# Performance work log

Measured on AMD Instinct MI355X. Metric: run time of the kernel, lower is better.

The kernel has to match this reference:

```python
"""Hybrid bidirectional encoder trunk (DEPTH layers) applied to two request batches that share one set of weights.

Each layer has parallel head groups over one mixing width of 1024. A single combined input projection of the
residual stream x has its columns split among three token mixers, and all of them read the same x:
  A  differential attention, 4 heads (two softmax maps per head, learned lambda, per-head RMSNorm)
  B  multi-head latent attention, 6 heads (low-rank q / kv latents, decoupled shared rotary key)
  C  dilated sliding-window attention, 6 heads in 3 (window, dilation) groups (128,1) (512,4) (2048,16);
     keys are gathered by stride and the group outputs are weighted by their softmax denominators.
The head-group outputs are concatenated and passed through one output projection. After that come a DeepNorm
post-LayerNorm, a hierarchical mixture of SwiGLU experts (top-1 group, then top-2 experts inside it) and a
second DeepNorm post-LayerNorm.

Inputs:  x_prompt (BATCH, SEQ, D_MODEL), x_sample (DEC_BATCH, DEC_SEQ, D_MODEL), and the per-layer weights
         stacked on a leading DEPTH axis.
Outputs: (y_prompt (BATCH, SEQ, D_MODEL), y_sample (DEC_BATCH, DEC_SEQ, D_MODEL)).
"""
import math
import jax
import jax.numpy as jnp
from jax import lax
import numpy as np

D_MODEL = 1024
BATCH = 16
SEQ = 2048
DEPTH = 4
DEC_BATCH = 8
DEC_SEQ = 4096

HEAD_DIM = 64
ROPE_THETA = 10000.0
Q_BLOCK = 128
LN_EPS = 1e-5
RMS_EPS = 1e-6
NEG_INF = -1e30

A_HEADS = 4
A_HALF = HEAD_DIM // 2
A_W = A_HEADS * HEAD_DIM

B_HEADS = 6
B_Q_RANK = 256
B_KV_RANK = 128
B_NOPE = 64
B_ROPE = 32
B_V = 64
B_W = B_HEADS * B_V

C_GROUPS = ((128, 1), (512, 4), (2048, 16))
C_HPG = 2
C_HEADS = C_HPG * len(C_GROUPS)
C_W = C_HEADS * HEAD_DIM

COL_A = 3 * A_W
COL_B = B_Q_RANK + B_KV_RANK + B_ROPE
COL_C = 3 * C_W
IN_COLS = COL_A + COL_B + COL_C
MIX_W = A_W + B_W + C_W

N_GROUPS = 4
EXPERTS_PER_GROUP = 8
N_EXPERTS = N_GROUPS * EXPERTS_PER_GROUP
TOP_K_INNER = 2
D_EXPERT = 512
MOE_BLOCK = 128

DN_ALPHA = (2 * DEPTH) ** 0.25
DN_BETA = (8 * DEPTH) ** -0.25


def rope_tables(seq, dim):
    inv_freq = 1.0 / (ROPE_THETA ** (jnp.arange(0, dim, 2, dtype=jnp.float32) / dim))
    ang = jnp.arange(seq, dtype=jnp.float32)[:, None] * inv_freq[None, :]
    return jnp.cos(ang), jnp.sin(ang)


def apply_rope(x, cos, sin):
    shape = (1, x.shape[1]) + (1,) * (x.ndim - 3) + (cos.shape[-1],)
    c = cos.reshape(shape).astype(x.dtype)
    s = sin.reshape(shape).astype(x.dtype)
    x1, x2 = jnp.split(x, 2, axis=-1)
    return jnp.concatenate([x1 * c - x2 * s, x1 * s + x2 * c], axis=-1)


def layer_norm(x, g, b):
    xf = x.astype(jnp.float32)
    mu = jnp.mean(xf, axis=-1, keepdims=True)
    var = jnp.mean(jnp.square(xf - mu), axis=-1, keepdims=True)
    return ((xf - mu) * lax.rsqrt(var + LN_EPS) * g.astype(jnp.float32) + b.astype(jnp.float32)).astype(x.dtype)


def rms_norm(x, g):
    xf = x.astype(jnp.float32)
    ms = jnp.mean(jnp.square(xf), axis=-1, keepdims=True)
    return (xf * lax.rsqrt(ms + RMS_EPS) * g.astype(jnp.float32)).astype(x.dtype)


def to_query_blocks(t):
    b, s = t.shape[:2]
    return jnp.moveaxis(t.reshape((b, s // Q_BLOCK, Q_BLOCK) + t.shape[2:]), 1, 0)


def from_query_blocks(o):
    o = jnp.moveaxis(o, 0, 1)
    return o.reshape((o.shape[0], o.shape[1] * o.shape[2]) + o.shape[3:])


def differential_attention(q, k, v, lam):
    q = q * (A_HALF ** -0.5)

    def block(qb):
        s = jnp.einsum('bqhcd,bkhcd->bchqk', qb, k, preferred_element_type=jnp.float32)
        p = jax.nn.softmax(s, axis=-1)
        w = (p[:, 0] - lam * p[:, 1]).astype(v.dtype)
        return jnp.einsum('bhqk,bkhd->bqhd', w, v)

    return from_query_blocks(lax.map(block, to_query_blocks(q)))


def latent_attention(q_nope, q_rope, k_nope, k_rope, v):
    scale = (B_NOPE + B_ROPE) ** -0.5

    def block(args):
        qn, qr = args
        s = (jnp.einsum('bqhd,bkhd->bhqk', qn, k_nope, preferred_element_type=jnp.float32)
             + jnp.einsum('bqhr,bkr->bhqk', qr, k_rope, preferred_element_type=jnp.float32)) * scale
        p = jax.nn.softmax(s, axis=-1).astype(v.dtype)
        return jnp.einsum('bhqk,bkhd->bqhd', p, v)

    return from_query_blocks(lax.map(block, (to_query_blocks(q_nope), to_query_blocks(q_rope))))


def dilated_window_attention(q, k, v, r, side):
    b, s_len, h, d = q.shape
    L = s_len // r
    nb = -(-L // side)
    lp = nb * side

    def to_sub(t):
        return jnp.swapaxes(t.reshape(b, L, r, h, d), 1, 2).reshape(b * r, L, h, d)

    def from_sub(t):
        rest = t.shape[2:]
        return jnp.swapaxes(t.reshape((b, r, L) + rest), 1, 2).reshape((b, s_len) + rest)

    qs = to_sub(q * (d ** -0.5))
    qs = jnp.pad(qs, ((0, 0), (0, lp - L), (0, 0), (0, 0))).reshape(b * r, nb, side, h, d)
    pad_kv = ((0, 0), (side, lp - L + side), (0, 0), (0, 0))

    def windows(t):
        tb = jnp.pad(to_sub(t), pad_kv).reshape(b * r, nb + 2, side, h, d)
        return jnp.concatenate([tb[:, :-2], tb[:, 1:-1], tb[:, 2:]], axis=2)

    kw, vw = windows(k), windows(v)
    s = jnp.einsum('bnqhd,bnkhd->bnhqk', qs, kw, preferred_element_type=jnp.float32)
    qi = jnp.arange(side)[:, None]
    kt = jnp.arange(3 * side)[None, :]
    rel = kt - side - qi
    kidx = jnp.arange(nb)[:, None, None] * side + kt[None] - side
    valid = (jnp.abs(rel) <= side)[None] & (kidx >= 0) & (kidx < L)
    s = jnp.where(valid[None, :, None], s, NEG_INF)
    lse = jax.nn.logsumexp(s, axis=-1)
    p = jnp.exp(s - lse[..., None]).astype(v.dtype)
    o = jnp.einsum('bnhqk,bnkhd->bnqhd', p, vw).reshape(b * r, lp, h, d)[:, :L]
    lse = jnp.swapaxes(lse, 2, 3).reshape(b * r, lp, h)[:, :L]
    return from_sub(o), from_sub(lse)


def dilated_mixture_attention(q, k, v):
    outs, lses = [], []
    for g, (window, dil) in enumerate(C_GROUPS):
        hs = slice(g * C_HPG, (g + 1) * C_HPG)
        o, l = dilated_window_attention(q[:, :, hs], k[:, :, hs], v[:, :, hs], dil, window // (2 * dil))
        outs.append(o)
        lses.append(l)
    alpha = jax.nn.softmax(jnp.stack(lses), axis=0)
    return jnp.concatenate([o * a[..., None].astype(o.dtype) for o, a in zip(outs, alpha)], axis=2)


def expert_dispatch(xf, eid, ew, w1, w3, w2):
    n, d = xf.shape
    a = n * TOP_K_INNER
    e_flat = eid.reshape(a).astype(jnp.int32)
    order = jnp.argsort(e_flat)
    e_sorted = e_flat[order]
    counts = jnp.bincount(e_flat, length=N_EXPERTS).astype(jnp.int32)
    padded = (counts + MOE_BLOCK - 1) // MOE_BLOCK * MOE_BLOCK
    pad_end = jnp.cumsum(padded)
    pad_start = pad_end - padded
    start = jnp.cumsum(counts) - counts
    dest = pad_start[e_sorted] + jnp.arange(a, dtype=jnp.int32) - start[e_sorted]
    n_blocks = -(-(a + N_EXPERTS * (MOE_BLOCK - 1)) // MOE_BLOCK)
    p_len = n_blocks * MOE_BLOCK
    slot_tok = jnp.full((p_len,), n, jnp.int32).at[dest].set((order // TOP_K_INNER).astype(jnp.int32))
    slot_w = jnp.zeros((p_len,), xf.dtype).at[dest].set(ew.reshape(a)[order].astype(xf.dtype))
    blk_start = jnp.arange(n_blocks, dtype=jnp.int32) * MOE_BLOCK
    blk_exp = jnp.minimum(jnp.searchsorted(pad_end, blk_start, side='right'), N_EXPERTS - 1)
    x_pad = jnp.concatenate([xf, jnp.zeros((1, d), xf.dtype)], axis=0)

    def run(args):
        tok, e = args
        xb = x_pad[tok]
        hid = jax.nn.silu(xb @ w1[e]) * (xb @ w3[e])
        return hid @ w2[e]

    yb = lax.map(run, (slot_tok.reshape(n_blocks, MOE_BLOCK), blk_exp)).reshape(p_len, d)
    y = jnp.zeros((n + 1, d), xf.dtype).at[slot_tok].add(yb * slot_w[:, None])
    return y[:n]


def hierarchical_moe(x, w_coarse, w_fine, w1, w3, w2):
    b, s, d = x.shape
    xf = x.reshape(b * s, d)
    cl = jnp.einsum('nd,dg->ng', xf, w_coarse).astype(jnp.float32)
    cp = jax.nn.softmax(cl, axis=-1)
    grp = jnp.argmax(cl, axis=-1)
    pg = jnp.take_along_axis(cp, grp[:, None], axis=1)[:, 0]
    fl = jnp.einsum('nd,gde->nge', xf, w_fine).astype(jnp.float32)
    fl = jnp.take_along_axis(fl, grp[:, None, None], axis=1)[:, 0]
    tv, ti = lax.top_k(fl, TOP_K_INNER)
    tw = jax.nn.softmax(tv, axis=-1) * pg[:, None]
    eid = grp[:, None] * EXPERTS_PER_GROUP + ti
    return expert_dispatch(xf, eid, tw, w1, w3, w2).reshape(b, s, d)


def encoder_layer(x, layer_idx, rope_a, rope_b, rope_c, w_in, lam_vecs, subln_g, q_norm_g, w_uq,
                  kv_norm_g, w_ukv, w_out, ln1_g, ln1_b, w_coarse, w_fine, w1, w3, w2, ln2_g, ln2_b):
    b, s, _ = x.shape
    h = x @ w_in
    h_a, h_b, h_c = jnp.split(h, [COL_A, COL_A + COL_B], axis=-1)

    qa, ka, va = jnp.split(h_a, 3, axis=-1)
    qa = apply_rope(qa.reshape(b, s, A_HEADS, 2, A_HALF), *rope_a)
    ka = apply_rope(ka.reshape(b, s, A_HEADS, 2, A_HALF), *rope_a)
    va = va.reshape(b, s, A_HEADS, HEAD_DIM)
    lam_init = 0.8 - 0.6 * math.exp(-0.3 * layer_idx)
    lv = lam_vecs.astype(jnp.float32)
    lam = jnp.exp(jnp.sum(lv[0] * lv[1])) - jnp.exp(jnp.sum(lv[2] * lv[3])) + lam_init
    oa = rms_norm(differential_attention(qa, ka, va, lam), subln_g) * (1.0 - lam_init)

    c_q, c_kv, k_rope = jnp.split(h_b, [B_Q_RANK, B_Q_RANK + B_KV_RANK], axis=-1)
    qb = (rms_norm(c_q, q_norm_g) @ w_uq).reshape(b, s, B_HEADS, B_NOPE + B_ROPE)
    q_nope, q_rope = jnp.split(qb, [B_NOPE], axis=-1)
    kvb = (rms_norm(c_kv, kv_norm_g) @ w_ukv).reshape(b, s, B_HEADS, B_NOPE + B_V)
    k_nope, vb = jnp.split(kvb, [B_NOPE], axis=-1)
    ob = latent_attention(q_nope, apply_rope(q_rope, *rope_b), k_nope, apply_rope(k_rope, *rope_b), vb)

    qc, kc, vc = [t.reshape(b, s, C_HEADS, HEAD_DIM) for t in jnp.split(h_c, 3, axis=-1)]
    oc = dilated_mixture_attention(apply_rope(qc, *rope_c), apply_rope(kc, *rope_c), vc)

    mix = jnp.concatenate([oa.reshape(b, s, A_W), ob.reshape(b, s, B_W), oc.reshape(b, s, C_W)], axis=-1) @ w_out
    x = layer_norm(DN_ALPHA * x + mix, ln1_g, ln1_b)
    x = layer_norm(DN_ALPHA * x + hierarchical_moe(x, w_coarse, w_fine, w1, w3, w2), ln2_g, ln2_b)
    return x


def setup_inputs(seed: int = 0) -> dict:
    key = jax.random.key(seed)
    ks = jax.random.split(key, 20)
    f32 = jnp.float32

    def nrm(k, shape, scale):
        return jax.random.normal(k, shape, f32) * scale

    in_scale = np.concatenate([
        np.ones(2 * A_W), np.full(A_W, DN_BETA),
        np.ones(COL_B),
        np.ones(2 * C_W), np.full(C_W, DN_BETA)]).astype(np.float32)
    ukv_scale = np.tile(np.concatenate([np.ones(B_NOPE), np.full(B_V, DN_BETA)]), B_HEADS).astype(np.float32)
    return {
        'x_prompt': nrm(ks[0], (BATCH, SEQ, D_MODEL), 1.0),
        'x_sample': nrm(ks[1], (DEC_BATCH, DEC_SEQ, D_MODEL), 1.0),
        'w_in': nrm(ks[2], (DEPTH, D_MODEL, IN_COLS), D_MODEL ** -0.5) * in_scale,
        'diff_lambda': nrm(ks[3], (DEPTH, 4, A_HALF), 0.1),
        'diff_subln': 1.0 + nrm(ks[4], (DEPTH, HEAD_DIM), 0.1),
        'mla_q_norm': 1.0 + nrm(ks[5], (DEPTH, B_Q_RANK), 0.1),
        'mla_w_uq': nrm(ks[6], (DEPTH, B_Q_RANK, B_HEADS * (B_NOPE + B_ROPE)), B_Q_RANK ** -0.5),
        'mla_kv_norm': 1.0 + nrm(ks[7], (DEPTH, B_KV_RANK), 0.1),
        'mla_w_ukv': nrm(ks[8], (DEPTH, B_KV_RANK, B_HEADS * (B_NOPE + B_V)), B_KV_RANK ** -0.5) * ukv_scale,
        'w_out': nrm(ks[9], (DEPTH, MIX_W, D_MODEL), MIX_W ** -0.5 * DN_BETA),
        'ln1_g': 1.0 + nrm(ks[10], (DEPTH, D_MODEL), 0.1),
        'ln1_b': nrm(ks[11], (DEPTH, D_MODEL), 0.02),
        'moe_w_coarse': nrm(ks[12], (DEPTH, D_MODEL, N_GROUPS), D_MODEL ** -0.5),
        'moe_w_fine': nrm(ks[13], (DEPTH, N_GROUPS, D_MODEL, EXPERTS_PER_GROUP), D_MODEL ** -0.5),
        'moe_w1': nrm(ks[14], (DEPTH, N_EXPERTS, D_MODEL, D_EXPERT), D_MODEL ** -0.5),
        'moe_w3': nrm(ks[15], (DEPTH, N_EXPERTS, D_MODEL, D_EXPERT), D_MODEL ** -0.5 * DN_BETA),
        'moe_w2': nrm(ks[16], (DEPTH, N_EXPERTS, D_EXPERT, D_MODEL), D_EXPERT ** -0.5 * DN_BETA),
        'ln2_g': 1.0 + nrm(ks[17], (DEPTH, D_MODEL), 0.1),
        'ln2_b': nrm(ks[18], (DEPTH, D_MODEL), 0.02),
    }


def reference(x_prompt, x_sample, w_in, diff_lambda, diff_subln, mla_q_norm, mla_w_uq, mla_kv_norm,
              mla_w_ukv, w_out, ln1_g, ln1_b, moe_w_coarse, moe_w_fine, moe_w1, moe_w3, moe_w2, ln2_g, ln2_b):
    def trunk(x):
        s = x.shape[1]
        rope_a = rope_tables(s, A_HALF)
        rope_b = rope_tables(s, B_ROPE)
        rope_c = rope_tables(s, HEAD_DIM)
        for l in range(DEPTH):
            x = encoder_layer(x, l, rope_a, rope_b, rope_c, w_in[l], diff_lambda[l], diff_subln[l],
                              mla_q_norm[l], mla_w_uq[l], mla_kv_norm[l], mla_w_ukv[l], w_out[l],
                              ln1_g[l], ln1_b[l], moe_w_coarse[l], moe_w_fine[l], moe_w1[l], moe_w3[l],
                              moe_w2[l], ln2_g[l], ln2_b[l])
        return x

    y_prompt = trunk(x_prompt)
    y_sample = trunk(x_sample)
    return (y_prompt, y_sample)
```

## Files before the change

### kernel.hip

```cpp
#include <hip/hip_runtime.h>
#include <cstdio>
#include <cstdint>

#ifndef OPT_ATTN
#define OPT_ATTN 1
#endif
#ifndef OPT_GEMM
#define OPT_GEMM 1
#endif
#ifndef MK_ONE_LAUNCH
#define MK_ONE_LAUNCH 1
#endif

#define GAS __attribute__((address_space(1)))
#define LAS __attribute__((address_space(3)))
typedef unsigned short bf16_t;
typedef short bf16x8 __attribute__((ext_vector_type(8)));
typedef float f32x4 __attribute__((ext_vector_type(4)));
typedef float f32x2 __attribute__((ext_vector_type(2)));
typedef float f32x16 __attribute__((ext_vector_type(16)));
typedef unsigned u32x4 __attribute__((ext_vector_type(4)));
typedef unsigned u32x2 __attribute__((ext_vector_type(2)));
typedef GAS unsigned gu32;
#define RLX_AGENT __ATOMIC_RELAXED, __HIP_MEMORY_SCOPE_AGENT
#define LDS_WAIT() asm volatile("s_waitcnt lgkmcnt(0)" ::: "memory")
#define VM_WAIT() asm volatile("s_waitcnt vmcnt(0)" ::: "memory")
#define MFMA32(a, b, c) __builtin_amdgcn_mfma_f32_32x32x16_bf16(a, b, c, 0, 0, 0)

__device__ __forceinline__ unsigned f2bf(float f) { unsigned u = __builtin_bit_cast(unsigned, f); return (u + 0x7fffu + ((u >> 16) & 1u)) >> 16; }
__device__ __forceinline__ unsigned pk2(float lo, float hi) { return f2bf(lo) | (f2bf(hi) << 16); }
__device__ __forceinline__ float bf2f(unsigned short b) { return __builtin_bit_cast(float, (unsigned)b << 16); }
__device__ __forceinline__ int crow(int r, int hi) { return (r & 3) + 8 * (r >> 2) + 4 * hi; }
template <int K> __device__ __forceinline__ float shx(float v) { static_assert(K < 32, "xor 32: use xsum32 / xmax32 / xpair32"); return __uint_as_float((unsigned)__builtin_amdgcn_ds_swizzle((int)__float_as_uint(v), (K << 10) | 0x1f)); }
__device__ __forceinline__ float xsum32(float v) { auto rr = __builtin_amdgcn_permlane32_swap(__float_as_uint(v), __float_as_uint(v), false, false); return __uint_as_float(rr[0]) + __uint_as_float(rr[1]); }
__device__ __forceinline__ float xmax32(float v) { auto rr = __builtin_amdgcn_permlane32_swap(__float_as_uint(v), __float_as_uint(v), false, false); return fmaxf(__uint_as_float(rr[0]), __uint_as_float(rr[1])); }
__device__ __forceinline__ float xpair32(float lo, float hi) { auto rr = __builtin_amdgcn_permlane32_swap(__float_as_uint(lo), __float_as_uint(hi), false, false); return __uint_as_float(rr[0]) + __uint_as_float(rr[1]); }
__device__ __forceinline__ float wave_sum(float v) {
    v += shx<1>(v); v += shx<2>(v); v += shx<4>(v); v += shx<8>(v); v += shx<16>(v);
    return xsum32(v);
}
__device__ __forceinline__ float fast_exp2(float x) { return __builtin_amdgcn_exp2f(x); }

constexpr int NTOK = 65536, DM = 1024, DEPTH = 4;
constexpr int NTOK_P = 32768;
constexpr int HP = 2560;
constexpr int HC_AQ = 0, HC_AK = 256, HC_AV = 512, HC_CQ_LAT = 768, HC_CKV = 1024, HC_KROPE = 1152, HC_CQ = 1280, HC_CK = 1664, HC_CV = 2048;
constexpr int QBP = 768, KVP = 768;
constexpr int MIX_A = 0, MIX_B = 256, MIX_C = 640;
constexpr int NEXP = 32, DEXP = 512;
constexpr float LOG2E = 1.4426950408889634f;
constexpr float SC_A = 0.17677669529663687f * LOG2E;
constexpr float SC_B = 0.10206207261596575f * LOG2E;
constexpr float SC_C = 0.125f * LOG2E;
constexpr float DN_ALPHA = 1.681792830507429f;
constexpr float LN_EPS = 1e-5f, RMS_EPS = 1e-6f;

constexpr size_t MiB = 1u << 20;
constexpr size_t WS_CTL = 0, CTL_ZERO_BYTES = 1 * MiB;
constexpr size_t WS_ROPE32 = 4 * MiB;
constexpr size_t WS_ROPE64 = 5 * MiB;
constexpr size_t WS_WIN = 8 * MiB;
constexpr size_t WS_WOUT = 28 * MiB;
constexpr size_t WS_WUQ = 36 * MiB;
constexpr size_t WS_WUKV = 38 * MiB;
constexpr size_t WS_W13 = 40 * MiB;
constexpr size_t WS_W2 = 104 * MiB;
constexpr size_t WS_XB = 136 * MiB;
constexpr size_t WS_H = 264 * MiB;
constexpr size_t WS_QB = 584 * MiB;
constexpr size_t WS_KVB = 680 * MiB;
constexpr size_t WS_MIX = 776 * MiB;
constexpr size_t WS_RSTD = 904 * MiB;
constexpr size_t WS_LSEC = 905 * MiB;
constexpr size_t WS_TW = 907 * MiB;
constexpr size_t WS_LIST = 908 * MiB;
constexpr size_t WS_END = 924 * MiB;
constexpr size_t WS_HID = WS_H;
constexpr size_t WS_YB = WS_H + 136 * MiB;
static_assert(WS_YB + 256 * MiB <= WS_KVB + 96 * MiB, "YB overlay");
constexpr int LIST_CAP = 131072;
constexpr int CW_TMO = 0;
constexpr int CW_CNT = 64;
constexpr int CW_BAR = 4096;

constexpr int RING_BYTES = 131072;
constexpr int MISC_OFF = RING_BYTES + 320;
constexpr int LDS_BYTES = 147456;
constexpr int NWAVES = 8, NTHREADS = 512;

#define XB_TMO      128
#define XB_XCNT(j)  (256  + 64 * (j))
#define XB_XSUB(j)  (1280 + 64 * (j))
#define XB_XGEN(j)  (2304 + 64 * (j))
#define XB_TOP      3328
#define XB_TOPGEN   3392
#define XCD_BAR_WORDS 3456
#define XB_SPIN_CAP (1u << 22)
__device__ __forceinline__ unsigned xb_ld(unsigned* p)              { return __hip_atomic_load(p, __ATOMIC_RELAXED, __HIP_MEMORY_SCOPE_AGENT); }
__device__ __forceinline__ unsigned xb_add(unsigned* p, unsigned v) { return __hip_atomic_fetch_add(p, v, __ATOMIC_RELAXED, __HIP_MEMORY_SCOPE_AGENT); }
__device__ __forceinline__ unsigned xb_xcc_id() { return (unsigned)__builtin_amdgcn_s_getreg((3 << 11) | 20) & 0xFu; }
#define XB_SPIN(cond, bar) do { unsigned _sp = 0; while (cond) { __builtin_amdgcn_s_sleep(1); \
    if ((++_sp & 255u) == 0u) { if (xb_ld(&(bar)[XB_TMO])) break; if (_sp > XB_SPIN_CAP) { atomicAdd(&(bar)[XB_TMO], 1u); break; } } } } while (0)
struct XcdBarrier { unsigned* bar; unsigned x; volatile LAS unsigned* st; };
__device__ __forceinline__ XcdBarrier xcd_barrier_post(unsigned* bar, volatile LAS unsigned* st) {
    XcdBarrier b; b.bar = bar; b.x = xb_xcc_id(); b.st = st;
    if (threadIdx.x == 0) (void)xb_add(&bar[XB_XCNT(b.x)], 1u);
    return b;
}
__device__ __forceinline__ void xcd_barrier_complete(unsigned* bar, unsigned x, unsigned& nloc, unsigned& nx) {
    const unsigned G = gridDim.x * gridDim.y * gridDim.z;
    unsigned sum, cnt, mine, sp = 0u;
    for (;;) {
        sum = 0u; cnt = 0u; mine = 0u;
#pragma unroll
        for (unsigned j = 0; j < 16; ++j) { const unsigned c = xb_ld(&bar[XB_XCNT(j)]); sum += c; cnt += (c > 0u) ? 1u : 0u; mine = (j == x) ? c : mine; }
        if (sum == G) break;
        __builtin_amdgcn_s_sleep(1);
        if ((++sp & 255u) == 0u) { if (xb_ld(&bar[XB_TMO])) break; if (sp > XB_SPIN_CAP) { atomicAdd(&bar[XB_TMO], 1u); break; } }
    }
    nloc = mine > 0u ? mine : 1u; nx = cnt > 0u ? cnt : 1u;
}
__device__ __forceinline__ void xcd_barrier(const XcdBarrier& b) {
    asm volatile("s_waitcnt vmcnt(0)" ::: "memory");
    __syncthreads();
    if (threadIdx.x == 0) {
        unsigned* bar = b.bar;
        __builtin_amdgcn_s_waitcnt(0);
        unsigned nloc = b.st[0], nx = b.st[1];
        if (nloc == 0u) { xcd_barrier_complete(bar, b.x, nloc, nx); b.st[0] = nloc; b.st[1] = nx; }
        const unsigned old = xb_add(&bar[XB_XSUB(b.x)], 1u);
        const unsigned gen = old / nloc;
        if (old + 1u == (gen + 1u) * nloc) {
            __builtin_amdgcn_fence(__ATOMIC_RELEASE, "agent");
            asm volatile("s_waitcnt vmcnt(0)" ::: "memory");
            const unsigned og = xb_add(&bar[XB_TOP], 1u);
            const unsigned tg = og / nx;
            if (og + 1u == (tg + 1u) * nx) xb_add(&bar[XB_TOPGEN], 1u);
            else XB_SPIN(xb_ld(&bar[XB_TOPGEN]) == tg, bar);
            __builtin_amdgcn_fence(__ATOMIC_ACQUIRE, "agent");
            xb_add(&bar[XB_XGEN(b.x)], 1u);
            asm volatile("s_waitcnt vmcnt(0)" ::: "memory");
        } else {
            XB_SPIN(xb_ld(&bar[XB_XGEN(b.x)]) == gen, bar);
            __builtin_amdgcn_fence(__ATOMIC_ACQUIRE, "agent");
            asm volatile("s_waitcnt vmcnt(0)" ::: "memory");
        }
    }
    __syncthreads();
}

struct Args {
    const float* x_prompt; const float* x_sample; const float* w_in; const float* diff_lambda; const float* diff_subln; const float* mla_q_norm; const float* mla_w_uq;
    const float* mla_kv_norm; const float* mla_w_ukv; const float* w_out; const float* ln1_g; const float* ln1_b; const float* moe_w_coarse; const float* moe_w_fine;
    const float* moe_w1; const float* moe_w3; const float* moe_w2; const float* ln2_g; const float* ln2_b;
    float* out; unsigned char* ws; int ph_lo, ph_hi, use_bar, pad;
};
struct Frame {
    LAS unsigned char* lds; unsigned char* ldsg;
    int tid, lane, wave, G, gw, NGW, bid;
    gu32* ctl; unsigned char* ws;
};
__device__ __forceinline__ void launder(Frame& F) {
    int wv = F.wave; asm volatile("" : "+s"(wv)); F.wave = wv;
    int t; asm volatile("v_mbcnt_lo_u32_b32 %0, -1, 0\n\tv_mbcnt_hi_u32_b32 %0, -1, %0" : "=v"(t)); F.lane = t; F.tid = wv * 64 + t;
    int b = (int)blockIdx.x; asm volatile("" : "+s"(b)); F.bid = b; F.gw = b * NWAVES + F.wave;
    unsigned char* w = F.ws; asm volatile("" : "+s"(w)); F.ws = w; F.ctl = (gu32*)(w + WS_CTL);
}
struct SeqInfo { int base, len, pos; };
__device__ __forceinline__ SeqInfo seqinfo(int m) { SeqInfo s; if (m < NTOK_P) { s.base = m & ~2047; s.len = 2048; } else { s.base = m & ~4095; s.len = 4096; } s.pos = m - s.base; return s; }

template <class ColMap>
__device__ __forceinline__ void transpose_item(const float* W, int N, bf16_t* WT, int ldd, LAS float* scr, int k0, int n0, const ColMap& cm, const float* kscale, int lane) {
    const int sc = cm(n0 + (lane & 31));
#pragma unroll 8
    for (int i = 0; i < 32; ++i) { const int kk = 2 * i + (lane >> 5); float v = 0.f; if (sc >= 0) { v = W[(size_t)(k0 + kk) * N + sc]; if (kscale) v *= kscale[k0 + kk]; } scr[kk * 33 + (lane & 31)] = v; }
    LDS_WAIT(); asm volatile("" ::: "memory");
    const int c = lane & 7;
#pragma unroll
    for (int j = 0; j < 4; ++j) { const int n = (lane >> 3) + 8 * j; const LAS float* s = scr + (8 * c) * 33 + n;
        u32x4 o; o.x = pk2(s[0 * 33], s[1 * 33]); o.y = pk2(s[2 * 33], s[3 * 33]); o.z = pk2(s[4 * 33], s[5 * 33]); o.w = pk2(s[6 * 33], s[7 * 33]);
        *(u32x4*)(WT + (size_t)(n0 + n) * ldd + k0 + 8 * c) = o; }
    LDS_WAIT(); asm volatile("" ::: "memory");
}
__device__ __forceinline__ void transpose_item_v4(const float* Wsrc, int N, bf16_t* WTdst, int ldd, LAS float* scr, int lane) {
    const int c4 = (lane & 7) * 4, kr = lane >> 3;
    f32x4 t[8];
#pragma unroll
    for (int i = 0; i < 8; ++i) t[i] = *(const f32x4*)(Wsrc + (size_t)(i * 8 + kr) * N + c4);
#pragma unroll
    for (int i = 0; i < 8; ++i) { const int kk = i * 8 + kr; scr[(c4 + 0) * 65 + kk] = t[i].x; scr[(c4 + 1) * 65 + kk] = t[i].y; scr[(c4 + 2) * 65 + kk] = t[i].z; scr[(c4 + 3) * 65 + kk] = t[i].w; }
    LDS_WAIT(); asm volatile("" ::: "memory");
    const int c = lane & 7;
#pragma unroll
    for (int j = 0; j < 4; ++j) { const int n = (lane >> 3) + 8 * j; const LAS float* p = scr + n * 65 + 8 * c;
        u32x4 o; o.x = pk2(p[0], p[1]); o.y = pk2(p[2], p[3]); o.z = pk2(p[4], p[5]); o.w = pk2(p[6], p[7]);
        *(u32x4*)(WTdst + (size_t)n * ldd + 8 * c) = o; }
    LDS_WAIT(); asm volatile("" ::: "memory");
}
struct WinMap {
    __device__ __forceinline__ int operator()(int n) const {
        if (n < 512) { const int t = n & 31; return (n & ~31) + (t >> 1) + 16 * (t & 1); }
        if (n < 1152) return n;
        if (n < 1184) { const int t = n - 1152; return 1152 + (t >> 1) + 16 * (t & 1); }
        if (n < 1280) return -1;
        if (n < 2048) { const int u = n - 1280, t = u & 63; return 1184 + (u & ~63) + (t >> 1) + 32 * (t & 1); }
        if (n < 2432) return 1952 + (n - 2048);
        return -1;
    }
};
struct UqMap { __device__ __forceinline__ int operator()(int n) const { if (n >= 576) return -1; const int h = n / 96, t = n - 96 * h; if (t < 64) return n; const int u = t - 64; return 96 * h + 64 + (u >> 1) + 16 * (u & 1); } };
struct IdMap { __device__ __forceinline__ int operator()(int n) const { return n; } };
struct W13Map { __device__ __forceinline__ int operator()(int n) const { return (n >> 8) * 128 + (n & 127); } };

__device__ __forceinline__ void p0_prologue(Frame& F, const Args& a) {
    LAS float* scr = (LAS float*)(F.lds + F.wave * 16384);
    { float2* r32 = (float2*)(F.ws + WS_ROPE32); float2* r64 = (float2*)(F.ws + WS_ROPE64);
      for (int i = F.gw * 64 + F.lane; i < 4096 * 16; i += F.NGW * 64) { const int pos = i >> 4, j = i & 15; const float inv = 1.0f / powf(10000.0f, (float)(2 * j) / 32.0f); const float ang = (float)pos * inv; r32[i] = make_float2(cosf(ang), sinf(ang)); }
      for (int i = F.gw * 64 + F.lane; i < 4096 * 32; i += F.NGW * 64) { const int pos = i >> 5, j = i & 31; const float inv = 1.0f / powf(10000.0f, (float)(2 * j) / 64.0f); const float ang = (float)pos * inv; r64[i] = make_float2(cosf(ang), sinf(ang)); } }
    constexpr int I_WIN = (1024 / 64) * (2560 / 32), I_WOUT = (1024 / 64) * (1024 / 32), I_UQ = (256 / 64) * (768 / 32), I_UKV = (256 / 64) * (768 / 32);
    constexpr int PER_L = I_WIN + I_WOUT + I_UQ + I_UKV;
    for (int it = F.gw; it < DEPTH * PER_L; it += F.NGW) {
        const int l = it / PER_L; int r = it - l * PER_L;
        if (r < I_WIN) { const int kb = r / 80, nb = r % 80; transpose_item(a.w_in + (size_t)l * 1024 * 2336, 2336, (bf16_t*)(F.ws + WS_WIN) + (size_t)l * 2560 * 1024, 1024, scr, kb * 64, nb * 32, WinMap(), nullptr, F.lane); continue; } r -= I_WIN;
        if (r < I_WOUT) { const int kb = r / 32, nb = r % 32; transpose_item(a.w_out + (size_t)l * 1024 * 1024, 1024, (bf16_t*)(F.ws + WS_WOUT) + (size_t)l * 1024 * 1024, 1024, scr, kb * 64, nb * 32, IdMap(), nullptr, F.lane); continue; } r -= I_WOUT;
        if (r < I_UQ) { const int kb = r / 24, nb = r % 24; transpose_item(a.mla_w_uq + (size_t)l * 256 * 576, 576, (bf16_t*)(F.ws + WS_WUQ) + (size_t)l * 768 * 256, 256, scr, kb * 64, nb * 32, UqMap(), a.mla_q_norm + l * 256, F.lane); continue; } r -= I_UQ;
        { const int kb = r / 24, nb = r % 24; bf16_t* dst = (bf16_t*)(F.ws + WS_WUKV) + (size_t)l * 768 * 256;
          if (kb < 2) transpose_item(a.mla_w_ukv + (size_t)l * 128 * 768, 768, dst, 256, scr, kb * 64, nb * 32, IdMap(), a.mla_kv_norm + l * 128, F.lane);
          else { const int c = F.lane & 7;
#pragma unroll
              for (int j = 0; j < 4; ++j) { const int n = (F.lane >> 3) + 8 * j; *(u32x4*)(dst + (size_t)(nb * 32 + n) * 256 + kb * 64 + 8 * c) = (u32x4){0u, 0u, 0u, 0u}; } } }
    }
    bf16_t* XB = (bf16_t*)(F.ws + WS_XB);
    for (int m = F.gw; m < NTOK; m += F.NGW) {
        const float* src = (m < NTOK_P) ? a.x_prompt + (size_t)m * DM : a.x_sample + (size_t)(m - NTOK_P) * DM;
#pragma unroll
        for (int j = 0; j < 4; ++j) { const f32x4 v = *((const f32x4*)src + F.lane + 64 * j); *((f32x4*)(a.out + (size_t)m * DM) + F.lane + 64 * j) = v;
            u32x2 w; w.x = pk2(v.x, v.y); w.y = pk2(v.z, v.w); *((u32x2*)(XB + (size_t)m * DM) + F.lane + 64 * j) = w; }
    }
}

template <class Epi, class RowMap>
__device__ __forceinline__ void sg_tile(const bf16_t* A, int lda, const bf16_t* B0, const bf16_t* B1, int ldb, int K, int m0, int c0, const Epi& E, const RowMap& RM, int lane) {
    const int r32 = lane & 31, hi = lane >> 5;
    const bf16_t* ap = A + (size_t)RM.src(m0 + r32) * lda + 8 * hi;
    const bf16_t* b0p = B0 + (size_t)r32 * ldb + 8 * hi;
    const bf16_t* b1p = B1 + (size_t)r32 * ldb + 8 * hi;
    f32x16 acc0 = {}, acc1 = {};
#pragma unroll 4
    for (int k = 0; k < K; k += 16) {
        const bf16x8 af = *(const bf16x8*)(ap + k), bf0 = *(const bf16x8*)(b0p + k), bf1 = *(const bf16x8*)(b1p + k);
        acc0 = MFMA32(bf0, af, acc0); acc1 = MFMA32(bf1, af, acc1);
    }
#pragma unroll
    for (int g = 0; g < 4; ++g) { const f32x4 v0 = {acc0[4 * g], acc0[4 * g + 1], acc0[4 * g + 2], acc0[4 * g + 3]}, v1 = {acc1[4 * g], acc1[4 * g + 1], acc1[4 * g + 2], acc1[4 * g + 3]};
        E.put(m0 + r32, c0, 8 * g + 4 * hi, v0, v1); }
}
struct IdRows { __device__ __forceinline__ int src(int m) const { return m; } };

__device__ __forceinline__ void store_bf8(bf16_t* p, f32x4 a, f32x4 b) { u32x4 w; w.x = pk2(a.x, a.y); w.y = pk2(a.z, a.w); w.z = pk2(b.x, b.y); w.w = pk2(b.z, b.w); *(u32x4*)p = w; }
__device__ __forceinline__ void store_bf4(bf16_t* p, f32x4 v) { u32x2 w; w.x = pk2(v.x, v.y); w.y = pk2(v.z, v.w); *(u32x2*)p = w; }
struct EpiH {
    static constexpr bool PERM = true;
    bf16_t* H; const float2* rope32; const float2* rope64;
    __device__ __forceinline__ f32x4 xf(int pos, int col, f32x4 v) const {
        if (col < 512 || (col >= HC_KROPE && col < HC_KROPE + 32)) {
            const int j0 = (col & 31) >> 1; const f32x4 cs = *(const f32x4*)(rope32 + pos * 16 + j0);
            f32x4 o; o.x = v.x * cs.x - v.y * cs.y; o.y = v.x * cs.y + v.y * cs.x; o.z = v.z * cs.z - v.w * cs.w; o.w = v.z * cs.w + v.w * cs.z;
            if (col < 256) o = o * SC_A; v = o;
        } else if (col >= HC_CQ && col < HC_CV) {
            const int j0 = ((col - HC_CQ) & 63) >> 1; const f32x4 cs = *(const f32x4*)(rope64 + pos * 32 + j0);
            f32x4 o; o.x = v.x * cs.x - v.y * cs.y; o.y = v.x * cs.y + v.y * cs.x; o.z = v.z * cs.z - v.w * cs.w; o.w = v.z * cs.w + v.w * cs.z;
            if (col < HC_CK) o = o * SC_C; v = o;
        }
        return v;
    }
    __device__ __forceinline__ void put4(int row, int col, f32x4 v) const { store_bf4(H + (size_t)row * HP + col, xf(seqinfo(row).pos, col, v)); }
    __device__ __forceinline__ void put(int row, int c0, int cc, f32x4 v0, f32x4 v1) const { put4(row, c0 + cc, v0); put4(row, c0 + 32 + cc, v1); }
    template <class U> __device__ __forceinline__ void put8(const U&, int row, int col, f32x4 v0, f32x4 v1) const { const int pos = seqinfo(row).pos; store_bf8(H + (size_t)row * HP + col, xf(pos, col, v0), xf(pos, col + 4, v1)); }
};
struct EpiUQ {
    static constexpr bool PERM = true;
    bf16_t* Q; const float* rstd; const float2* rope32;
    __device__ __forceinline__ f32x4 xf(int row, int col, f32x4 v, float rs) const {
        v = v * rs;
        const int t = col % 96;
        if (t >= 64) { const int pos = seqinfo(row).pos; const int j0 = (t - 64) >> 1; const f32x4 cs = *(const f32x4*)(rope32 + pos * 16 + j0);
            f32x4 o; o.x = v.x * cs.x - v.y * cs.y; o.y = v.x * cs.y + v.y * cs.x; o.z = v.z * cs.z - v.w * cs.w; o.w = v.z * cs.w + v.w * cs.z; v = o; }
        return v * SC_B;
    }
    __device__ __forceinline__ void put4(int row, int col, f32x4 v) const { if (col >= 576) return; store_bf4(Q + (size_t)row * QBP + col, xf(row, col, v, rstd[2 * row])); }
    template <class U> __device__ __forceinline__ void put8(const U&, int row, int col, f32x4 v0, f32x4 v1) const { if (col >= 576) return; const float rs = rstd[2 * row]; store_bf8(Q + (size_t)row * QBP + col, xf(row, col, v0, rs), xf(row, col + 4, v1, rs)); }
    __device__ __forceinline__ void put(int row, int c0, int cc, f32x4 v0, f32x4 v1) const { put4(row, c0 + cc, v0); put4(row, c0 + 32 + cc, v1); }
};
struct EpiUKV {
    static constexpr bool PERM = true;
    bf16_t* KV; const float* rstd;
    template <class U> __device__ __forceinline__ void put8(const U&, int row, int col, f32x4 v0, f32x4 v1) const { const float rs = rstd[2 * row + 1]; store_bf8(KV + (size_t)row * KVP + col, v0 * rs, v1 * rs); }
    __device__ __forceinline__ void put4(int row, int col, f32x4 v) const { store_bf4(KV + (size_t)row * KVP + col, v * rstd[2 * row + 1]); }
    __device__ __forceinline__ void put(int row, int c0, int cc, f32x4 v0, f32x4 v1) const { put4(row, c0 + cc, v0); put4(row, c0 + 32 + cc, v1); }
};
struct EpiRes {
    static constexpr bool PERM = false;
    float* X;
    template <class U> __device__ __forceinline__ void put4(const U&, int row, int col, f32x4 v) const { put4(row, col, v); }
    __device__ __forceinline__ void put4(int row, int col, f32x4 v) const { f32x4* p = (f32x4*)(X + (size_t)row * DM + col); *p = *p * DN_ALPHA + v; }
    __device__ __forceinline__ void put(int row, int c0, int cc, f32x4 v0, f32x4 v1) const { put4(row, c0 + cc, v0); put4(row, c0 + 32 + cc, v1); }
};
__device__ __forceinline__ float silu_f(float x) { return x / (1.0f + __expf(-x)); }
struct EpiHid {
    static constexpr bool PERM = true;
    bf16_t* HID;
    __device__ __forceinline__ f32x4 act(f32x4 g, f32x4 u) const { f32x4 o; o.x = silu_f(g.x) * u.x; o.y = silu_f(g.y) * u.y; o.z = silu_f(g.z) * u.z; o.w = silu_f(g.w) * u.w; return o; }
    template <class U> __device__ __forceinline__ void putp8(const U&, int row, int col, f32x4 g0, f32x4 g1, f32x4 u0, f32x4 u1) const { store_bf8(HID + (size_t)row * DEXP + col, act(g0, u0), act(g1, u1)); }
    __device__ __forceinline__ void putp(int row, int col, f32x4 g, f32x4 u) const { f32x4 o; o.x = silu_f(g.x) * u.x; o.y = silu_f(g.y) * u.y; o.z = silu_f(g.z) * u.z; o.w = silu_f(g.w) * u.w; store_bf4(HID + (size_t)row * DEXP + col, o); }
    __device__ __forceinline__ void put(int row, int c0, int cc, f32x4 v0, f32x4 v1) const { putp(row, c0 + cc, v0, v1); }
};
struct EpiY {
    bf16_t* YB; const float* tw; const int* list; int seg0, cnt;
    __device__ __forceinline__ void put4(int row, int col, f32x4 v) const { const int r = row - seg0; if (r >= cnt) return; const int a = list[r]; store_bf4(YB + (size_t)a * DM + col, v * tw[a]); }
    __device__ __forceinline__ void put(int row, int c0, int cc, f32x4 v0, f32x4 v1) const { put4(row, c0 + cc, v0); put4(row, c0 + 32 + cc, v1); }
};

struct EpiYO {
    static constexpr bool PERM = true;
    bf16_t* YB; const float* tw; const int* list; const LAS int* seg;
    template <class U> __device__ __forceinline__ void put8(const U& u, int row, int col, f32x4 v0, f32x4 v1) const {
        const int r = row - __builtin_amdgcn_readfirstlane(seg[u.e]); if (r >= __builtin_amdgcn_readfirstlane(seg[33 + u.e])) return; const int a = list[(size_t)u.e * LIST_CAP + r]; const float w = tw[a]; store_bf8(YB + (size_t)a * DM + col, v0 * w, v1 * w); }
};
template <class Epi>
__device__ __forceinline__ void sg_phase(Frame& F, const bf16_t* A, int lda, const bf16_t* Bt, int ldb, int M, int N, int K, const Epi& E) {
    const int nN = N / 64, items = (M / 32) * nN;
    for (int it = F.gw; it < items; it += F.NGW) { const int mt = it / nN, nt = it - mt * nN;
        sg_tile(A, lda, Bt + (size_t)(nt * 64) * ldb, Bt + (size_t)(nt * 64 + 32) * ldb, ldb, K, mt * 32, nt * 64, E, IdRows(), F.lane); }
}


namespace pg8 {
constexpr int BM = 256, BK = 64, HALF = 128, HTB = HALF * BK * 2, NXCD = 8, WGM = 8;
__host__ __device__ __forceinline__ int lds_byte(int r, int c) { const int st = (r >> 4) * 2 + (c >> 5), rr = r & 15, cc = c & 31, ob = rr * 64 + cc * 2; return st * 1024 + (ob ^ (((ob >> 9) & 1) << 5)); }
__host__ __device__ __forceinline__ void stage_rc(int b, int& R, int& C) { const int st = b / 1024, sb = b % 1024, swz = sb ^ (((sb >> 9) & 1) << 5); R = (st >> 1) * 16 + swz / 64; C = (st & 1) * 32 + (swz % 64) / 2; }
__host__ __device__ __forceinline__ int perm32(int rho) { const int n = rho >> 4, i = rho & 15; return 8 * (i >> 2) + 4 * n + (i & 3); }
struct Unit { int pm, pn, e; const char* a; const char* b; };
__device__ __forceinline__ bool order_next(int i, int G, int c, int nM, int nN, int& pm, int& pn) {
    const int nwg = nM * nN; const long L = (long)i * G + c; if (L >= nwg) return false;
    int wgid = (int)L; { const int q = nwg / NXCD, r = nwg % NXCD, xcd = wgid % NXCD, off = wgid / NXCD; wgid = (xcd < r ? xcd * (q + 1) : r * (q + 1) + (xcd - r) * q) + off; }
    const int nig = WGM * nN, gid = wgid / nig, fm = gid * WGM, gsz = (nM - fm) < WGM ? (nM - fm) : WGM;
    pm = fm + ((wgid % nig) % gsz); pn = (wgid % nig) / gsz; return true;
}
struct DenseSched {
    const char* A; const char* Bt; int nM, nN, G, c; size_t tstepA, tstepB;
    __device__ __forceinline__ void init(const bf16_t* A_, int lda, const bf16_t* Bt_, int M, int N, int K, int G_, int c_) { A = (const char*)A_; Bt = (const char*)Bt_; nM = M / BM; nN = N / BM; G = G_; c = c_; tstepA = (size_t)BM * lda * 2; tstepB = (size_t)BM * K * 2; }
    __device__ __forceinline__ bool next(int i, Unit& u) const { if (!order_next(i, G, c, nM, nN, u.pm, u.pn)) return false; u.e = 0; u.a = A + (size_t)u.pm * tstepA; u.b = Bt + (size_t)u.pn * tstepB; return true; }
    __device__ __forceinline__ unsigned arow(const Unit&, int) const { return 0u; }
};
template <class Epi, bool PAIR> struct EpiApply;
template <class Epi, class Sched, bool GATHER, bool PAIR>
__device__ __forceinline__ void gemm_phase(LAS unsigned char* lds, int tid, int K, int lda, const Sched& S, const Epi& E) {
    const int wid = __builtin_amdgcn_readfirstlane(tid >> 6), lane = tid & 63, wr = wid >> 2, wc = wid & 3, fr = lane & 15, fq = lane >> 4;
    const int nt = K / BK;
    unsigned voffA[2], voffB[2]; int RA[2], CA[2];
#pragma unroll
    for (int i = 0; i < 2; ++i) { int R, C; stage_rc(tid * 16 + i * 8192, R, C); const int Rb = Epi::PERM ? ((R & ~31) + perm32(R & 31)) : R; RA[i] = R; CA[i] = C;
        voffA[i] = (unsigned)(R * lda + C) * 2u; voffB[i] = (unsigned)(Rb * K + C) * 2u; }
    const size_t kstep = (size_t)(BK * 2);
    const size_t hstepA = (size_t)HALF * lda * 2, hstepB = (size_t)HALF * K * 2;
    const unsigned ldsw = (unsigned)wid * 1024u;
    const int aoff = lds_byte(wr * 64 + fr, fq * 8), boff = lds_byte(wc * 32 + fr, fq * 8);
#define PG8_SA(b, h) (((b) * 2 + (h)) * HTB)
#define PG8_SB(b, h) ((4 + (b) * 2 + (h)) * HTB)
#define PG8_STAGE(bufoff, gbase, voff) do { _Pragma("unroll") for (int _i = 0; _i < 2; ++_i) \
        __builtin_amdgcn_global_load_lds((const unsigned*)((const char*)(gbase) + (voff)[_i]), (LAS unsigned*)(lds + (bufoff) + ldsw + _i * 8192), 16, 0, 0); } while (0)
#define PG8_STAGE_A(bufoff, ab, vg, h, koff) do { if (GATHER) { PG8_STAGE(bufoff, (ab) + (koff), (vg)[h]); } else { PG8_STAGE(bufoff, (ab) + (h) * hstepA + (koff), voffA); } } while (0)
#define PG8_LDA(dst, b, h) do { _Pragma("unroll") for (int m = 0; m < 4; ++m) _Pragma("unroll") for (int k = 0; k < 2; ++k) dst[m][k] = *(const LAS bf16x8*)(lds + PG8_SA(b, h) + aoff + m * 2048 + k * 1024); } while (0)
#define PG8_LDB(dst, b, h) do { _Pragma("unroll") for (int n = 0; n < 2; ++n) _Pragma("unroll") for (int k = 0; k < 2; ++k) dst[n][k] = *(const LAS bf16x8*)(lds + PG8_SB(b, h) + boff + n * 2048 + k * 1024); } while (0)
#define PG8_MMA(ai, bj, At, Bt) do { __builtin_amdgcn_s_setprio(1); _Pragma("unroll") for (int m = 0; m < 4; ++m) _Pragma("unroll") for (int n = 0; n < 2; ++n) _Pragma("unroll") for (int k = 0; k < 2; ++k) \
        acc[ai][bj][m][n] = __builtin_amdgcn_mfma_f32_16x16x32_bf16(Bt[n][k], At[m][k], acc[ai][bj][m][n], 0, 0, 0); __builtin_amdgcn_s_setprio(0); } while (0)
#define PG8_WAIT_V(n) asm volatile("s_waitcnt vmcnt(" #n ")" ::: "memory")
#define PG8_WAIT_L(n) asm volatile("s_waitcnt lgkmcnt(" #n ")" ::: "memory")
#define PG8_BAR __builtin_amdgcn_s_barrier()
#define PG8_SCHED __builtin_amdgcn_sched_barrier(0)
    Unit cur, nxt; int ui = 0;
    if (!S.next(0, cur)) return;
    f32x4 acc[2][2][4][2];
#pragma unroll
    for (int a = 0; a < 2; ++a)
#pragma unroll
        for (int b = 0; b < 2; ++b)
#pragma unroll
            for (int m = 0; m < 4; ++m)
#pragma unroll
                for (int n = 0; n < 2; ++n) acc[a][b][m][n] = (f32x4){0.f, 0.f, 0.f, 0.f};
    bf16x8 At[4][2], B0[2][2], B1[2][2];
    unsigned vgc[2][2] = {{0u, 0u}, {0u, 0u}}, vgn[2][2] = {{0u, 0u}, {0u, 0u}};
    if (GATHER) {
#pragma unroll
        for (int h = 0; h < 2; ++h)
#pragma unroll
            for (int i = 0; i < 2; ++i) vgc[h][i] = S.arow(cur, h * HALF + RA[i]) * (unsigned)(lda * 2) + (unsigned)CA[i] * 2u;
    }
    const char* cA = cur.a; const char* cB = cur.b;
    PG8_STAGE(PG8_SB(0, 0), cB, voffB); PG8_STAGE(PG8_SB(0, 1), cB + hstepB, voffB); PG8_STAGE_A(PG8_SA(0, 0), cA, vgc, 0, 0); PG8_STAGE_A(PG8_SA(0, 1), cA, vgc, 1, 0);
    if (wr == 1) PG8_BAR;
    PG8_WAIT_V(2); PG8_BAR;
    PG8_STAGE(PG8_SB(1, 0), cB + kstep, voffB); PG8_STAGE_A(PG8_SA(1, 0), cA, vgc, 0, kstep); PG8_STAGE(PG8_SB(1, 1), cB + hstepB + kstep, voffB);
    PG8_WAIT_V(6); PG8_BAR;
    for (;;) {
        const bool has_next = S.next(ui + 1, nxt);
        const char* nA = has_next ? nxt.a : cA; const char* nB = has_next ? nxt.b : cB;
        if (GATHER) {
#pragma unroll
            for (int h = 0; h < 2; ++h)
#pragma unroll
                for (int i = 0; i < 2; ++i) vgn[h][i] = has_next ? (S.arow(nxt, h * HALF + RA[i]) * (unsigned)(lda * 2) + (unsigned)CA[i] * 2u) : vgc[h][i];
        }
#pragma clang loop unroll(disable)
        for (int t = 0; t < nt; t += 2) {
            const bool last = (t == nt - 2);
            const size_t k1 = (size_t)(t + 1) * kstep;
            const char* a2 = last ? nA : cA; const char* b2 = last ? nB : cB + (size_t)(t + 2) * kstep; const size_t ka2 = last ? 0 : (size_t)(t + 2) * kstep;
            const char* b3 = b2 + kstep; const size_t ka3 = ka2 + kstep;
            unsigned v2[2][2];
#pragma unroll
            for (int h = 0; h < 2; ++h)
#pragma unroll
                for (int i = 0; i < 2; ++i) v2[h][i] = last ? vgn[h][i] : vgc[h][i];
            PG8_LDB(B0, 0, 0); PG8_LDB(B1, 0, 1); PG8_SCHED; PG8_LDA(At, 0, 0); PG8_STAGE_A(PG8_SA(1, 1), cA, vgc, 1, k1);
            PG8_WAIT_V(8); PG8_WAIT_L(0); PG8_BAR; PG8_MMA(0, 0, At, B0); PG8_MMA(0, 1, At, B1); PG8_BAR; PG8_SCHED;
            PG8_LDA(At, 0, 1); PG8_STAGE(PG8_SB(0, 0), b2, voffB); PG8_STAGE(PG8_SB(0, 1), b2 + hstepB, voffB); PG8_STAGE_A(PG8_SA(0, 0), a2, v2, 0, ka2);
            PG8_WAIT_V(8); PG8_WAIT_L(0); PG8_BAR; PG8_MMA(1, 0, At, B0); PG8_MMA(1, 1, At, B1); PG8_BAR; PG8_SCHED;
            PG8_LDB(B0, 1, 0); PG8_LDB(B1, 1, 1); PG8_SCHED; PG8_LDA(At, 1, 0); PG8_STAGE_A(PG8_SA(0, 1), a2, v2, 1, ka2);
            PG8_WAIT_V(8); PG8_WAIT_L(0); PG8_BAR; PG8_MMA(0, 0, At, B0); PG8_MMA(0, 1, At, B1); PG8_BAR; PG8_SCHED;
            PG8_LDA(At, 1, 1); PG8_STAGE(PG8_SB(1, 0), b3, voffB); PG8_STAGE(PG8_SB(1, 1), b3 + hstepB, voffB); PG8_STAGE_A(PG8_SA(1, 0), a2, v2, 0, ka3);
            PG8_WAIT_V(8); PG8_WAIT_L(0); PG8_BAR; PG8_MMA(1, 0, At, B0); PG8_MMA(1, 1, At, B1); PG8_BAR; PG8_SCHED;
        }
        if (wr == 0) PG8_BAR;
        { int fr_ = fr, fq_ = fq; asm volatile("" : "+v"(fr_), "+v"(fq_));
          EpiApply<Epi, PAIR>::run(E, acc, cur, wr, wc, fr_, fq_); }
        if (!has_next) break;
#pragma unroll
        for (int a = 0; a < 2; ++a)
#pragma unroll
            for (int b = 0; b < 2; ++b)
#pragma unroll
                for (int m = 0; m < 4; ++m)
#pragma unroll
                    for (int n = 0; n < 2; ++n) acc[a][b][m][n] = (f32x4){0.f, 0.f, 0.f, 0.f};
        cur = nxt; cA = nA; cB = nB; ++ui;
        if (GATHER) {
#pragma unroll
            for (int h = 0; h < 2; ++h)
#pragma unroll
                for (int i = 0; i < 2; ++i) vgc[h][i] = vgn[h][i];
        }
        if (wr == 1) PG8_BAR;
    }
    PG8_WAIT_V(0);
    PG8_BAR;
#undef PG8_SA
#undef PG8_SB
#undef PG8_STAGE
#undef PG8_STAGE_A
#undef PG8_LDA
#undef PG8_LDB
#undef PG8_MMA
#undef PG8_WAIT_V
#undef PG8_WAIT_L
#undef PG8_BAR
#undef PG8_SCHED
}
template <class Epi> struct EpiApply<Epi, false> {
    static __device__ __forceinline__ void run(const Epi& E, const f32x4 (&acc)[2][2][4][2], const Unit& u, int wr, int wc, int fr, int fq) {
#pragma unroll
        for (int ai = 0; ai < 2; ++ai)
#pragma unroll
            for (int m = 0; m < 4; ++m) { const int row = u.pm * BM + ai * HALF + wr * 64 + m * 16 + fr;
#pragma unroll
                for (int bj = 0; bj < 2; ++bj) {
                    if constexpr (Epi::PERM) E.put8(u, row, u.pn * BM + bj * HALF + wc * 32 + 8 * fq, acc[ai][bj][m][0], acc[ai][bj][m][1]);
                    else { E.put4(u, row, u.pn * BM + bj * HALF + wc * 32 + 4 * fq, acc[ai][bj][m][0]); E.put4(u, row, u.pn * BM + bj * HALF + wc * 32 + 16 + 4 * fq, acc[ai][bj][m][1]); } }
                asm volatile("" ::: "memory"); }
    }
};
template <class Epi> struct EpiApply<Epi, true> {
    static __device__ __forceinline__ void run(const Epi& E, const f32x4 (&acc)[2][2][4][2], const Unit& u, int wr, int wc, int fr, int fq) {
#pragma unroll
        for (int ai = 0; ai < 2; ++ai)
#pragma unroll
            for (int m = 0; m < 4; ++m) { const int row = u.pm * BM + ai * HALF + wr * 64 + m * 16 + fr;
                E.putp8(u, row, u.pn * HALF + wc * 32 + 8 * fq, acc[ai][0][m][0], acc[ai][0][m][1], acc[ai][1][m][0], acc[ai][1][m][1]); asm volatile("" ::: "memory"); }
    }
};
}

__device__ __forceinline__ void rowstat_pass(Frame& F) {
    const bf16_t* H = (const bf16_t*)(F.ws + WS_H); float* rstd = (float*)(F.ws + WS_RSTD);
    for (int m = F.gw; m < NTOK; m += F.NGW) {
        const bf16_t* hr = H + (size_t)m * HP;
        const u32x2 q = *((const u32x2*)(hr + HC_CQ_LAT) + F.lane);
        const unsigned kv = *((const unsigned*)(hr + HC_CKV) + F.lane);
        float a0 = bf2f(q.x & 0xffff), a1 = bf2f(q.x >> 16), a2 = bf2f(q.y & 0xffff), a3 = bf2f(q.y >> 16), b0 = bf2f(kv & 0xffff), b1 = bf2f(kv >> 16);
        const float sq = wave_sum(a0 * a0 + a1 * a1 + a2 * a2 + a3 * a3), sk = wave_sum(b0 * b0 + b1 * b1);
        if (F.lane == 0) { rstd[2 * m] = 1.0f / sqrtf(sq * (1.0f / 256.0f) + RMS_EPS); rstd[2 * m + 1] = 1.0f / sqrtf(sk * (1.0f / 128.0f) + RMS_EPS); }
    }
}
__device__ __forceinline__ void red8(float (&v)[8], int lane) {
    float a[4], b[2], c;
#pragma unroll
    for (int i = 0; i < 4; ++i) a[i] = xpair32(v[i], v[i + 4]);
    { const bool up = (lane & 16) != 0;
#pragma unroll
      for (int i = 0; i < 2; ++i) { const float send = up ? a[i] : a[i + 2], keep = up ? a[i + 2] : a[i]; b[i] = keep + shx<16>(send); } }
    { const bool up = (lane & 8) != 0; const float send = up ? b[0] : b[1], keep = up ? b[1] : b[0]; c = keep + shx<8>(send); }
    c += shx<4>(c); c += shx<2>(c); c += shx<1>(c);
#pragma unroll
    for (int i = 0; i < 8; ++i) v[i] = __uint_as_float(__builtin_amdgcn_readlane(__float_as_uint(c), ((i >> 2) & 1) * 32 + ((i >> 1) & 1) * 16 + (i & 1) * 8));
}
__device__ __forceinline__ void red4(float (&v)[4], int lane) {
    float a[2], c;
#pragma unroll
    for (int i = 0; i < 2; ++i) a[i] = xpair32(v[i], v[i + 2]);
    { const bool up = (lane & 16) != 0; const float send = up ? a[0] : a[1], keep = up ? a[1] : a[0]; c = keep + shx<16>(send); }
    c += shx<8>(c); c += shx<4>(c); c += shx<2>(c); c += shx<1>(c);
#pragma unroll
    for (int i = 0; i < 4; ++i) v[i] = __uint_as_float(__builtin_amdgcn_readlane(__float_as_uint(c), ((i >> 1) & 1) * 32 + (i & 1) * 16));
}
__device__ __forceinline__ void ln1_route_pass(Frame& F, const Args& a, int layer) {
    bf16_t* XB = (bf16_t*)(F.ws + WS_XB); float* tw = (float*)(F.ws + WS_TW); int* list = (int*)(F.ws + WS_LIST);
    const float* g = a.ln1_g + layer * DM; const float* bb = a.ln1_b + layer * DM;
    const float* wc = a.moe_w_coarse + (size_t)layer * DM * 4; const float* wf = a.moe_w_fine + (size_t)layer * 4 * DM * 8;
    for (int q = F.tid; q < 4 * 1024 * 2; q += NTHREADS) { const int hf = q & 1, k = (q >> 1) & 1023, gg = q >> 11; const int l = (k & 255) >> 2, e = k & 3, j = k >> 8;
        *(LAS f32x4*)(F.lds + (size_t)(gg * 2048 + ((j * 4 + e) * 2 + hf) * 64 + l) * 16) = *((const f32x4*)wf + q); }
    f32x4 wcr[4][4];
#pragma unroll
    for (int j = 0; j < 4; ++j)
#pragma unroll
        for (int e = 0; e < 4; ++e) wcr[j][e] = *(const f32x4*)(wc + (size_t)(4 * F.lane + 256 * j + e) * 4);
    __syncthreads();
    f32x4 vn[2][4];
#pragma unroll
    for (int rr = 0; rr < 2; ++rr) { const int mm = F.gw + rr * F.NGW; if (mm < NTOK) {
#pragma unroll
        for (int j = 0; j < 4; ++j) vn[rr][j] = *((const f32x4*)(a.out + (size_t)mm * DM) + F.lane + 64 * j); } }
    for (int m0 = F.gw; m0 < NTOK; m0 += 2 * F.NGW) {
        f32x4 vc[2][4];
#pragma unroll
        for (int rr = 0; rr < 2; ++rr)
#pragma unroll
            for (int j = 0; j < 4; ++j) vc[rr][j] = vn[rr][j];
#pragma unroll
        for (int rr = 0; rr < 2; ++rr) { const int mm = m0 + (2 + rr) * F.NGW; if (mm < NTOK) {
#pragma unroll
            for (int j = 0; j < 4; ++j) vn[rr][j] = *((const f32x4*)(a.out + (size_t)mm * DM) + F.lane + 64 * j); } }
#pragma unroll
      for (int rr = 0; rr < 2; ++rr) { const int m = m0 + rr * F.NGW; if (m < NTOK) {
        float* xr = a.out + (size_t)m * DM;
        f32x4 v[4]; float s = 0.f;
#pragma unroll
        for (int j = 0; j < 4; ++j) { v[j] = vc[rr][j]; s += (v[j].x + v[j].y) + (v[j].z + v[j].w); }
        const float mean = wave_sum(s) * (1.f / DM); float s2 = 0.f;
#pragma unroll
        for (int j = 0; j < 4; ++j) { v[j] = v[j] - mean; s2 += (v[j].x * v[j].x + v[j].y * v[j].y) + (v[j].z * v[j].z + v[j].w * v[j].w); }
        const float rs = 1.f / sqrtf(wave_sum(s2) * (1.f / DM) + LN_EPS);
        float cl[4] = {0.f, 0.f, 0.f, 0.f};
#pragma unroll
        for (int j = 0; j < 4; ++j) { const int c = 4 * F.lane + 256 * j; const f32x4 gg = *(const f32x4*)(g + c), bv = *(const f32x4*)(bb + c); v[j] = v[j] * rs * gg + bv;
            *((f32x4*)xr + F.lane + 64 * j) = v[j]; u32x2 w; w.x = pk2(v[j].x, v[j].y); w.y = pk2(v[j].z, v[j].w); *((u32x2*)(XB + (size_t)m * DM) + F.lane + 64 * j) = w;
#pragma unroll
            for (int e = 0; e < 4; ++e) { const f32x4 w4 = wcr[j][e]; const float xe = v[j][e]; cl[0] += xe * w4.x; cl[1] += xe * w4.y; cl[2] += xe * w4.z; cl[3] += xe * w4.w; } }
        red4(cl, F.lane);
        int grp = 0; float cm = cl[0];
#pragma unroll
        for (int e = 1; e < 4; ++e) if (cl[e] > cm) { cm = cl[e]; grp = e; }
        float den = 0.f;
#pragma unroll
        for (int e = 0; e < 4; ++e) den += __expf(cl[e] - cm);
        const float pg = 1.0f / den;
        grp = __builtin_amdgcn_readfirstlane(grp);
        const LAS f32x4* wl = (const LAS f32x4*)(F.lds) + grp * 2048 + F.lane;
        float fl[8] = {0.f, 0.f, 0.f, 0.f, 0.f, 0.f, 0.f, 0.f};
#pragma unroll
        for (int j = 0; j < 4; ++j)
#pragma unroll
            for (int e = 0; e < 4; ++e) { const f32x4 wa = wl[((j * 4 + e) * 2) * 64], wb = wl[((j * 4 + e) * 2 + 1) * 64]; const float xe = v[j][e];
                fl[0] += xe * wa.x; fl[1] += xe * wa.y; fl[2] += xe * wa.z; fl[3] += xe * wa.w; fl[4] += xe * wb.x; fl[5] += xe * wb.y; fl[6] += xe * wb.z; fl[7] += xe * wb.w; }
        red8(fl, F.lane);
        int i0 = 0; float v0 = fl[0];
#pragma unroll
        for (int e = 1; e < 8; ++e) if (fl[e] > v0) { v0 = fl[e]; i0 = e; }
        int i1 = -1; float v1 = -3.0e38f;
#pragma unroll
        for (int e = 0; e < 8; ++e) if (e != i0 && fl[e] > v1) { v1 = fl[e]; i1 = e; }
        const float e1 = __expf(v1 - v0), w0 = pg / (1.0f + e1), w1 = pg * e1 / (1.0f + e1);
        if (F.lane < 2) { const int e = grp * 8 + (F.lane == 0 ? i0 : i1); const int a_id = 2 * m + F.lane;
            const unsigned pos = __hip_atomic_fetch_add(F.ctl + CW_CNT + layer * 64 + e, 1u, RLX_AGENT);
            list[(size_t)e * LIST_CAP + pos] = a_id; tw[a_id] = (F.lane == 0) ? w0 : w1; }
          } }
    }
    __syncthreads();
}
__device__ __forceinline__ void ln2_pass(Frame& F, const Args& a, int layer) {
    bf16_t* XB = (bf16_t*)(F.ws + WS_XB); const bf16_t* YB = (const bf16_t*)(F.ws + WS_YB);
    const float* g = a.ln2_g + layer * DM; const float* bb = a.ln2_b + layer * DM;
    f32x4 xn[2][4]; u32x2 pn[2][4], qn[2][4];
#define LN2_LOAD(rr, mm) do { const bf16_t* y0_ = YB + (size_t)(2 * (mm)) * DM; _Pragma("unroll") for (int j = 0; j < 4; ++j) { xn[rr][j] = *((const f32x4*)(a.out + (size_t)(mm) * DM) + F.lane + 64 * j); \
        pn[rr][j] = *((const u32x2*)y0_ + F.lane + 64 * j); qn[rr][j] = *((const u32x2*)(y0_ + DM) + F.lane + 64 * j); } } while (0)
#pragma unroll
    for (int rr = 0; rr < 2; ++rr) { const int mm = F.gw + rr * F.NGW; if (mm < NTOK) LN2_LOAD(rr, mm); }
    for (int m0 = F.gw; m0 < NTOK; m0 += 2 * F.NGW) {
        f32x4 xc[2][4]; u32x2 pc[2][4], qc[2][4];
#pragma unroll
        for (int rr = 0; rr < 2; ++rr)
#pragma unroll
            for (int j = 0; j < 4; ++j) { xc[rr][j] = xn[rr][j]; pc[rr][j] = pn[rr][j]; qc[rr][j] = qn[rr][j]; }
#pragma unroll
        for (int rr = 0; rr < 2; ++rr) { const int mm = m0 + (2 + rr) * F.NGW; if (mm < NTOK) LN2_LOAD(rr, mm); }
#pragma unroll
        for (int rr = 0; rr < 2; ++rr) { const int m = m0 + rr * F.NGW; if (m < NTOK) {
            float* xr = a.out + (size_t)m * DM;
            f32x4 v[4]; float s = 0.f;
#pragma unroll
            for (int j = 0; j < 4; ++j) { v[j] = xc[rr][j] * DN_ALPHA; const u32x2 p = pc[rr][j], q = qc[rr][j];
                v[j].x += bf2f(p.x & 0xffff) + bf2f(q.x & 0xffff); v[j].y += bf2f(p.x >> 16) + bf2f(q.x >> 16); v[j].z += bf2f(p.y & 0xffff) + bf2f(q.y & 0xffff); v[j].w += bf2f(p.y >> 16) + bf2f(q.y >> 16);
                s += (v[j].x + v[j].y) + (v[j].z + v[j].w); }
            const float mean = wave_sum(s) * (1.f / DM); float s2 = 0.f;
#pragma unroll
            for (int j = 0; j < 4; ++j) { v[j] = v[j] - mean; s2 += (v[j].x * v[j].x + v[j].y * v[j].y) + (v[j].z * v[j].z + v[j].w * v[j].w); }
            const float rs = 1.f / sqrtf(wave_sum(s2) * (1.f / DM) + LN_EPS);
#pragma unroll
            for (int j = 0; j < 4; ++j) { const int c = 4 * F.lane + 256 * j; const f32x4 gg = *(const f32x4*)(g + c), bv = *(const f32x4*)(bb + c); v[j] = v[j] * rs * gg + bv;
                *((f32x4*)xr + F.lane + 64 * j) = v[j]; u32x2 w; w.x = pk2(v[j].x, v[j].y); w.y = pk2(v[j].z, v[j].w); *((u32x2*)(XB + (size_t)m * DM) + F.lane + 64 * j) = w; }
        } }
    }
#undef LN2_LOAD
}
__device__ __forceinline__ void moe_convert(Frame& F, const Args& a, int layer) {
    LAS float* scr = (LAS float*)(F.lds + F.wave * 16384);
    constexpr int I_13 = (1024 / 64) * (1024 / 32), I_2 = (512 / 64) * (1024 / 32), PER_E = I_13 + I_2;
    for (int it = F.gw; it < NEXP * PER_E; it += F.NGW) {
        const int e = it / PER_E; int r = it - e * PER_E; const size_t le = (size_t)layer * NEXP + e;
        if (r < I_13) { const int kb = r / 32, nb = r % 32; const float* src = ((nb >> 2) & 1) ? a.moe_w3 : a.moe_w1;
            const int sc0 = ((32 * nb) >> 8) * 128 + ((32 * nb) & 127);
            transpose_item_v4(src + le * 1024 * 512 + (size_t)(kb * 64) * 512 + sc0, 512, (bf16_t*)(F.ws + WS_W13) + (size_t)e * 1024 * 1024 + (size_t)(nb * 32) * 1024 + kb * 64, 1024, scr, F.lane); }
        else { r -= I_13; const int kb = r / 32, nb = r % 32;
            transpose_item_v4(a.moe_w2 + le * 512 * 1024 + (size_t)(kb * 64) * 1024 + nb * 32, 1024, (bf16_t*)(F.ws + WS_W2) + (size_t)e * 1024 * 512 + (size_t)(nb * 32) * 512 + kb * 64, 512, scr, F.lane); }
    }
}

struct RowSrc { const bf16_t* p; long pitch; };
constexpr int SA_P = 0, SA_V = 4096, SA_AL = 12288, SA_RL = 12544;
template <int NC0, int NC1, int MODE>
__device__ __forceinline__ void sattn_core(const bf16x8* qf, RowSrc k0, RowSrc k1, RowSrc vs, int kb_lo, int kb_hi, int qidx0, float lse_ref, LAS unsigned char* scr, int lane, f32x16* o, float& lse_out) {
    const int r32 = lane & 31, hi = lane >> 5;
    LAS bf16_t* Pb = (LAS bf16_t*)(scr + SA_P); LAS bf16_t* Vb = (LAS bf16_t*)(scr + SA_V); LAS float* Al = (LAS float*)(scr + SA_AL);
    float m = -1.0e30f, l = 0.f;
    if (MODE != 1) { o[0] = f32x16{}; o[1] = f32x16{}; }
    for (int kb = kb_lo; kb < kb_hi; ++kb) {
        const long key = (long)kb * 32 + r32;
        f32x16 s = {};
#pragma unroll
        for (int c = 0; c < NC0; ++c) { const bf16x8 kf = *(const bf16x8*)(k0.p + key * k0.pitch + 16 * c + 8 * hi); s = MFMA32(kf, qf[c], s); }
#pragma unroll
        for (int c = 0; c < NC1; ++c) { const bf16x8 kf = *(const bf16x8*)(k1.p + key * k1.pitch + 16 * c + 8 * hi); s = MFMA32(kf, qf[NC0 + c], s); }
        bool valid[16];
#pragma unroll
        for (int r = 0; r < 16; ++r) { if (MODE == 0) valid[r] = true; else { const int d = kb * 32 + crow(r, hi) - (qidx0 + r32); valid[r] = (d <= 64 && d >= -64); } }
        float p[16];
        if (MODE == 2) {
#pragma unroll
            for (int r = 0; r < 16; ++r) p[r] = valid[r] ? fast_exp2(s[r] - lse_ref) : 0.f;
        } else {
            float mx = -1.0e30f;
#pragma unroll
            for (int r = 0; r < 16; ++r) if (valid[r]) mx = fmaxf(mx, s[r]);
            mx = xmax32(mx);
            const float mn = fmaxf(m, mx), alpha = fast_exp2(m - mn); m = mn;
            float ps = 0.f;
#pragma unroll
            for (int r = 0; r < 16; ++r) { p[r] = valid[r] ? fast_exp2(s[r] - mn) : 0.f; ps += p[r]; }
            l = l * alpha + ps;
            if (MODE == 0) { if (hi == 0) Al[r32] = alpha; }
        }
        if (MODE != 1) {
#pragma unroll
            for (int g = 0; g < 4; ++g) { u32x2 w; w.x = pk2(p[4 * g], p[4 * g + 1]); w.y = pk2(p[4 * g + 2], p[4 * g + 3]); *(LAS u32x2*)(Pb + r32 * 40 + 8 * g + 4 * hi) = w; }
#pragma unroll
            for (int i = 0; i < 4; ++i) { const int idx = i * 64 + lane, kr = idx >> 3, pc = idx & 7; *(LAS u32x4*)(Vb + kr * 72 + pc * 8) = *(const u32x4*)(vs.p + ((long)kb * 32 + kr) * vs.pitch + pc * 8); }
            LDS_WAIT();
            if (MODE == 0) {
#pragma unroll
                for (int r = 0; r < 16; ++r) { const float al = Al[crow(r, hi)]; o[0][r] *= al; o[1][r] *= al; }
            }
#pragma unroll
            for (int st = 0; st < 2; ++st) {
                const bf16x8 pf = *(const LAS bf16x8*)(Pb + r32 * 40 + 16 * st + 8 * hi);
#pragma unroll
                for (int db = 0; db < 2; ++db) { bf16x8 vf;
#pragma unroll
                    for (int j = 0; j < 8; ++j) vf[j] = (short)Vb[(16 * st + 8 * hi + j) * 72 + 32 * db + r32];
                    o[db] = MFMA32(pf, vf, o[db]); }
            }
            LDS_WAIT();
        }
    }
    if (MODE != 2) { l = xsum32(l); lse_out = m + __log2f(l); }
    if (MODE == 0) {
        LAS float* Rl = (LAS float*)(scr + SA_RL);
        if (hi == 0) Rl[r32] = 1.0f / l;
        LDS_WAIT();
#pragma unroll
        for (int r = 0; r < 16; ++r) { const float rl = Rl[crow(r, hi)]; o[0][r] *= rl; o[1][r] *= rl; }
        LDS_WAIT();
    }
}

__device__ __forceinline__ void sattn_phase(Frame& F, const Args& a, int layer, int kind_lo) {
    const bf16_t* H = (const bf16_t*)(F.ws + WS_H); const bf16_t* QB = (const bf16_t*)(F.ws + WS_QB); const bf16_t* KVB = (const bf16_t*)(F.ws + WS_KVB);
    bf16_t* MIX = (bf16_t*)(F.ws + WS_MIX); const float* lsec = (const float*)(F.ws + WS_LSEC);
    LAS unsigned char* scr = F.lds + F.wave * 16384;
    const int lane = F.lane, r32 = lane & 31, hi = lane >> 5;
    float lam, lam_init;
    { const float* lv = a.diff_lambda + layer * 128; float d1 = 0.f, d2 = 0.f;
      for (int i = 0; i < 32; ++i) { d1 += lv[i] * lv[32 + i]; d2 += lv[64 + i] * lv[96 + i]; }
      lam_init = 0.8f - 0.6f * expf(-0.3f * (float)layer); lam = expf(d1) - expf(d2) + lam_init; }
    constexpr int NRB = NTOK / 32;
    const int items = NRB * (4 + 6 + 6);
    for (int it = kind_lo * NRB + F.gw; it < items; it += F.NGW) {
        const int kind = it / NRB, rb = it - kind * NRB; const int m0 = rb * 32; const SeqInfo si = seqinfo(m0);
#if !OPT_ATTN
        if (kind < 4) {
            const int h = kind; f32x16 o0[2], o1[2]; float dummy;
            for (int c = 0; c < 2; ++c) {
                bf16x8 qf[2];
#pragma unroll
                for (int d0 = 0; d0 < 2; ++d0) qf[d0] = *(const bf16x8*)(H + (size_t)(m0 + r32) * HP + HC_AQ + h * 64 + c * 32 + 16 * d0 + 8 * hi);
                const RowSrc ks{H + (size_t)si.base * HP + HC_AK + h * 64 + c * 32, HP}, vs{H + (size_t)si.base * HP + HC_AV + h * 64, HP};
                sattn_core<2, 0, 0>(qf, ks, ks, vs, 0, si.len / 32, 0, 0.f, scr, lane, c == 0 ? o0 : o1, dummy);
            }
            const float* sg = a.diff_subln + layer * 64; const float g0 = sg[r32], g1 = sg[32 + r32];
#pragma unroll
            for (int r = 0; r < 16; ++r) { const float x0 = o0[0][r] - lam * o1[0][r], x1 = o0[1][r] - lam * o1[1][r]; float ss = x0 * x0 + x1 * x1;
                ss += shx<1>(ss); ss += shx<2>(ss); ss += shx<4>(ss); ss += shx<8>(ss); ss += shx<16>(ss);
                const float rs = (1.0f - lam_init) / sqrtf(ss * (1.0f / 64.0f) + RMS_EPS);
                bf16_t* op = MIX + (size_t)(m0 + crow(r, hi)) * DM + MIX_A + h * 64 + r32;
                op[0] = (bf16_t)f2bf(x0 * rs * g0); op[32] = (bf16_t)f2bf(x1 * rs * g1); }
        } else if (kind < 10) {
            const int h = kind - 4; f32x16 o[2]; float dummy; bf16x8 qf[6];
#pragma unroll
            for (int d0 = 0; d0 < 6; ++d0) qf[d0] = *(const bf16x8*)(QB + (size_t)(m0 + r32) * QBP + h * 96 + 16 * d0 + 8 * hi);
            const RowSrc k0{KVB + (size_t)si.base * KVP + h * 128, KVP}, k1{H + (size_t)si.base * HP + HC_KROPE, HP}, vs{KVB + (size_t)si.base * KVP + h * 128 + 64, KVP};
            sattn_core<4, 2, 0>(qf, k0, k1, vs, 0, si.len / 32, 0, 0.f, scr, lane, o, dummy);
#pragma unroll
            for (int r = 0; r < 16; ++r) { bf16_t* op = MIX + (size_t)(m0 + crow(r, hi)) * DM + MIX_B + h * 64 + r32; op[0] = (bf16_t)f2bf(o[0][r]); op[32] = (bf16_t)f2bf(o[1][r]); }
        } else
#endif
        {
            const int gj = kind - 10, g = gj >> 1, hh = gj;
            const int dil = (g == 0) ? 1 : (g == 1 ? 4 : 16); const int L = si.len / dil, bpr = L / 32;
            const int w = (m0 - si.base) / 32, rho = w / bpr, ib = w - rho * bpr, i0 = ib * 32;
            const size_t qrow = (size_t)si.base + (size_t)(i0 + r32) * dil + rho;
            bf16x8 qf[4];
#pragma unroll
            for (int d0 = 0; d0 < 4; ++d0) qf[d0] = *(const bf16x8*)(H + qrow * HP + HC_CQ + hh * 64 + 16 * d0 + 8 * hi);
            const int j = gj & 1; const float l0 = lsec[(0 * (size_t)NTOK + qrow) * 2 + j], l1 = lsec[(1 * (size_t)NTOK + qrow) * 2 + j], l2 = lsec[(2 * (size_t)NTOK + qrow) * 2 + j];
            const float lm = fmaxf(l0, fmaxf(l1, l2)); const float lref = lm + __log2f(fast_exp2(l0 - lm) + fast_exp2(l1 - lm) + fast_exp2(l2 - lm));
            const RowSrc ks{H + ((size_t)si.base + rho) * HP + HC_CK + hh * 64, (long)HP * dil}, vs{H + ((size_t)si.base + rho) * HP + HC_CV + hh * 64, (long)HP * dil};
            int kb_lo = ib - 2, kb_hi = ib + 3; if (kb_lo < 0) kb_lo = 0; if (kb_hi > bpr) kb_hi = bpr;
            f32x16 o[2]; float dummy;
            sattn_core<4, 0, 2>(qf, ks, ks, vs, kb_lo, kb_hi, i0, lref, scr, lane, o, dummy);
#pragma unroll
            for (int r = 0; r < 16; ++r) { const size_t orow = (size_t)si.base + (size_t)(i0 + crow(r, hi)) * dil + rho; bf16_t* op = MIX + orow * DM + MIX_C + hh * 64 + r32; op[0] = (bf16_t)f2bf(o[0][r]); op[32] = (bf16_t)f2bf(o[1][r]); }
        }
    }
}
__device__ __forceinline__ void cstat_phase(Frame& F) {
    const bf16_t* H = (const bf16_t*)(F.ws + WS_H); float* lsec = (float*)(F.ws + WS_LSEC);
    LAS unsigned char* scr = F.lds + F.wave * 16384;
    const int lane = F.lane, r32 = lane & 31, hi = lane >> 5;
    constexpr int NRB = NTOK / 32;
    for (int it = F.gw; it < NRB * 6; it += F.NGW) {
        const int gj = it / NRB, rb = it - gj * NRB, g = gj >> 1, j = gj & 1; const int m0 = rb * 32; const SeqInfo si = seqinfo(m0);
        const int dil = (g == 0) ? 1 : (g == 1 ? 4 : 16); const int L = si.len / dil, bpr = L / 32;
        const int w = (m0 - si.base) / 32, rho = w / bpr, ib = w - rho * bpr, i0 = ib * 32;
        const size_t qrow = (size_t)si.base + (size_t)(i0 + r32) * dil + rho;
        bf16x8 qf[4];
#pragma unroll
        for (int d0 = 0; d0 < 4; ++d0) qf[d0] = *(const bf16x8*)(H + qrow * HP + HC_CQ + gj * 64 + 16 * d0 + 8 * hi);
        const RowSrc ks{H + ((size_t)si.base + rho) * HP + HC_CK + gj * 64, (long)HP * dil};
        int kb_lo = ib - 2, kb_hi = ib + 3; if (kb_lo < 0) kb_lo = 0; if (kb_hi > bpr) kb_hi = bpr;
        float lse; sattn_core<4, 0, 1>(qf, ks, ks, ks, kb_lo, kb_hi, i0, 0.f, scr, lane, nullptr, lse);
        if (hi == 0) lsec[((size_t)g * NTOK + qrow) * 2 + j] = lse;
    }
}


namespace at {
typedef short s16x4 __attribute__((ext_vector_type(4)));
typedef short v4i16_t __attribute__((ext_vector_type(4)));
typedef LAS const unsigned char* lds_cptr;
constexpr int LDS_K = 0, KSLOT_MAX = 12288, LDS_V = 3 * KSLOT_MAX, VSLOT = 8192, LDS_WS = LDS_V + 3 * VSLOT, LDS_OST = LDS_WS + 8 * 256, LDS_TOTAL = LDS_OST + 8 * 8192;
static_assert(LDS_TOTAL <= RING_BYTES, "attention LDS");
constexpr float THR = 8.0f;
__device__ __forceinline__ void glds16(const void* g, unsigned lds_dst) {
    unsigned keep; asm volatile("s_mov_b32 %0, m0\n\ts_mov_b32 m0, %2\n\ts_nop 0\n\tglobal_load_lds_dwordx4 %1, off\n\ts_mov_b32 m0, %0" : "=&s"(keep) : "v"(g), "s"(lds_dst) : "memory"); }
__device__ __forceinline__ s16x4 vtr(lds_cptr p) { return __builtin_bit_cast(s16x4, __builtin_amdgcn_ds_read_tr16_b64_v4i16((LAS v4i16_t*)p)); }
__device__ __forceinline__ unsigned cvtpk(float lo, float hi) { typedef float f2 __attribute__((ext_vector_type(2))); typedef __bf16 b2 __attribute__((ext_vector_type(2))); f2 v = {lo, hi}; b2 b = __builtin_convertvector(v, b2); return __builtin_bit_cast(unsigned, b); }
#define AT_MX3(a, b, c) __builtin_fmaxf(__builtin_fmaxf((a), (b)), (c))
__device__ __forceinline__ float rowmax(const f32x16& p0, const f32x16& p1) {
    float a = AT_MX3(p0[0], p0[1], p1[0]), b = AT_MX3(p0[2], p0[3], p1[1]); a = AT_MX3(a, p1[2], p1[3]);
#pragma unroll
    for (int r = 4; r < 16; r += 4) { a = AT_MX3(a, p0[r], p0[r + 1]); b = AT_MX3(b, p0[r + 2], p0[r + 3]); a = AT_MX3(a, p1[r], p1[r + 1]); b = AT_MX3(b, p1[r + 2], p1[r + 3]); }
    float m = __builtin_fmaxf(a, b); auto rr = __builtin_amdgcn_permlane32_swap(__float_as_uint(m), __float_as_uint(m), false, false);
    return __builtin_fmaxf(__uint_as_float(rr[0]), __uint_as_float(rr[1])); }
#define AT_WAIT_BAR(N) asm volatile("s_waitcnt vmcnt(" #N ") lgkmcnt(0)\n\ts_barrier" ::: "memory")

struct Src { const bf16_t* p; long pitch; };
template <int NC, int NK0, int NK1>
__device__ __forceinline__ void stream(LAS unsigned char* lds, int tid, const bf16_t* qrow, Src k0, Src k1, Src vs, int NT, f32x16& o0, f32x16& o1, float& lsum) {
    asm volatile("" : "+v"(tid));
    constexpr int SLOTK = 2 * NC * 1024, NDMA = (NK1 > 0) ? 3 : 2;
    const int lane = tid & 63, r32 = lane & 31, hi = lane >> 5; const int wid = __builtin_amdgcn_readfirstlane(tid >> 6);
    const unsigned lds0 = (unsigned)(uintptr_t)lds;
    LAS float* wsf = (LAS float*)(lds + LDS_WS) + wid * 64;
    const bf16_t* ksA = k0.p + (long)lane * k0.pitch + (wid % NK0) * 8;
    const bf16_t* ksB = (NK1 > 0) ? k1.p + (long)lane * k1.pitch + (wid % (NK1 > 0 ? NK1 : 1)) * 8 : k0.p;
    const bf16_t* vsp = vs.p + (long)(16 * (wid & 3) + (lane >> 2)) * vs.pitch + (wid >> 2) * 32 + (lane & 3) * 8;
    const unsigned kdA = lds0 + LDS_K + (wid % NK0) * 1024, kdB = lds0 + LDS_K + (NK0 + (wid % (NK1 > 0 ? NK1 : 1))) * 1024, vd = lds0 + LDS_V + wid * 1024;
    const long ktA = 64 * k0.pitch, ktB = 64 * k1.pitch, vt = 64 * vs.pitch;
#define AT_DMA_K(t, slot) do { glds16(ksA + (long)(t) * ktA, (unsigned)__builtin_amdgcn_readfirstlane(kdA + (slot) * SLOTK)); if (NK1 > 0) glds16(ksB + (long)(t) * ktB, (unsigned)__builtin_amdgcn_readfirstlane(kdB + (slot) * SLOTK)); } while (0)
#define AT_DMA_V(t, slot) glds16(vsp + (long)(t) * vt, (unsigned)__builtin_amdgcn_readfirstlane(vd + (slot) * VSLOT))
    const lds_cptr kp0 = (lds_cptr)lds + LDS_K + hi * 1024 + r32 * 16;
    const lds_cptr vp0 = (lds_cptr)lds + LDS_V + ((lane >> 4) & 1) * 32 + (lane & 3) * 8 + (4 * hi + ((lane & 15) >> 2)) * 64;
    AT_DMA_K(0, 0); AT_DMA_V(0, 0); if (NT > 1) AT_DMA_K(1, 1);
    bf16x8 qr[NC];
#pragma unroll
    for (int d0 = 0; d0 < NC; ++d0) qr[d0] = *(const bf16x8*)(qrow + 16 * d0 + 8 * hi);
    float mhat = 0.f, l = 0.f; f32x16 oa = {}, ob = {}, negm = {}, S0, S1; u32x4 pw0, pw1, pw2, pw3;
    asm volatile("" : "+v"(negm));
    AT_WAIT_BAR(0);
    __builtin_amdgcn_s_waitcnt(0);
#pragma unroll
    for (int d0 = 0; d0 < NC; ++d0) asm volatile("" : "+v"(qr[d0]));
    constexpr bool QLDS = (NC > 2);
    const lds_cptr qb = (lds_cptr)lds + LDS_OST + wid * 8192 + lane * 16;
    if (QLDS) {
#pragma unroll
        for (int d0 = 0; d0 < NC; ++d0) *(LAS bf16x8*)(lds + LDS_OST + wid * 8192 + lane * 16 + d0 * 1024) = qr[d0];
        LDS_WAIT();
    }
    int kc = 0, kn1 = 1, kn2 = 2, vpv = 2, vcu = 0, vnx = 1;
    bf16x8 kf[2 * NC], vf[8];
#define AT_SB() __builtin_amdgcn_sched_barrier(0)
#define AT_KRD(kp_, d0) do { kf[2 * (d0)] = *(const LAS bf16x8*)((kp_) + (d0) * 2048); kf[2 * (d0) + 1] = *(const LAS bf16x8*)((kp_) + (d0) * 2048 + 512); if (QLDS) qr[d0] = *(const LAS bf16x8*)(qb + (d0) * 1024); } while (0)
#define AT_KHEAD(slot) do { const lds_cptr kp_ = kp0 + (slot) * SLOTK; AT_KRD(kp_, 0); } while (0)
#define AT_VF(i) ({ const s16x4 lo_ = vtr(vp_ + (((i) >> 2) * 4096 + ((i) & 3) * 1024)), hi_ = vtr(vp_ + (((i) >> 2) * 4096 + ((i) & 3) * 1024 + 512)); (bf16x8){lo_[0], lo_[1], lo_[2], lo_[3], hi_[0], hi_[1], hi_[2], hi_[3]}; })
#define AT_VHEAD(slot) do { const lds_cptr vp_ = vp0 + (slot) * VSLOT; vf[0] = AT_VF(0); vf[4] = AT_VF(4); } while (0)
#define AT_QKM(slot) do { const lds_cptr kp_ = kp0 + (slot) * SLOTK; \
        _Pragma("unroll") for (int d0 = 0; d0 < NC; ++d0) { if (d0 + 1 < NC) AT_KRD(kp_, d0 + 1); \
            if (d0 == 0) { S0 = MFMA32(kf[0], qr[0], negm); S1 = MFMA32(kf[1], qr[0], negm); } else { S0 = MFMA32(kf[2 * d0], qr[d0], S0); S1 = MFMA32(kf[2 * d0 + 1], qr[d0], S1); } AT_SB(); } } while (0)
#define AT_PVM(slot) do { const lds_cptr vp_ = vp0 + (slot) * VSLOT; \
        vf[1] = AT_VF(1); vf[5] = AT_VF(5); oa = MFMA32(__builtin_bit_cast(bf16x8, pw0), vf[0], oa); ob = MFMA32(__builtin_bit_cast(bf16x8, pw0), vf[4], ob); AT_SB(); \
        vf[2] = AT_VF(2); vf[6] = AT_VF(6); oa = MFMA32(__builtin_bit_cast(bf16x8, pw1), vf[1], oa); ob = MFMA32(__builtin_bit_cast(bf16x8, pw1), vf[5], ob); AT_SB(); \
        vf[3] = AT_VF(3); vf[7] = AT_VF(7); oa = MFMA32(__builtin_bit_cast(bf16x8, pw2), vf[2], oa); ob = MFMA32(__builtin_bit_cast(bf16x8, pw2), vf[6], ob); AT_SB(); \
        oa = MFMA32(__builtin_bit_cast(bf16x8, pw3), vf[3], oa); ob = MFMA32(__builtin_bit_cast(bf16x8, pw3), vf[7], ob); AT_SB(); } while (0)
#define AT_SM(first) do { const float rm_ = rowmax(S0, S1); \
        if ((first) || __any(rm_ > THR)) { const float dl_ = (first) ? rm_ : __builtin_fmaxf(rm_, 0.f); mhat += dl_; \
            _Pragma("unroll") for (int r = 0; r < 16; ++r) { S0[r] -= dl_; S1[r] -= dl_; negm[r] = -mhat; } asm volatile("" : "+v"(negm)); \
            if (!(first)) { const float f_ = fast_exp2(-dl_); l *= f_; if (hi == 0) wsf[r32] = f_; LDS_WAIT(); \
                _Pragma("unroll") for (int r = 0; r < 16; ++r) { const float g_ = wsf[crow(r, hi)]; oa[r] *= g_; ob[r] *= g_; } LDS_WAIT(); } } \
        float sacc_ = 0.f; \
        _Pragma("unroll") for (int r = 0; r < 16; ++r) { S0[r] = fast_exp2(S0[r]); S1[r] = fast_exp2(S1[r]); sacc_ += S0[r] + S1[r]; } l += sacc_; \
        pw0 = (u32x4){cvtpk(S0[0], S0[1]), cvtpk(S0[2], S0[3]), cvtpk(S0[4], S0[5]), cvtpk(S0[6], S0[7])}; pw1 = (u32x4){cvtpk(S0[8], S0[9]), cvtpk(S0[10], S0[11]), cvtpk(S0[12], S0[13]), cvtpk(S0[14], S0[15])}; \
        pw2 = (u32x4){cvtpk(S1[0], S1[1]), cvtpk(S1[2], S1[3]), cvtpk(S1[4], S1[5]), cvtpk(S1[6], S1[7])}; pw3 = (u32x4){cvtpk(S1[8], S1[9]), cvtpk(S1[10], S1[11]), cvtpk(S1[12], S1[13]), cvtpk(S1[14], S1[15])}; } while (0)
#define AT_STEP_WAIT(t) do { if ((t) + 2 < NT) { if (NDMA == 3) AT_WAIT_BAR(3); else AT_WAIT_BAR(2); } else AT_WAIT_BAR(0); } while (0)
#define AT_ROT() do { const int a_ = kc; kc = kn1; kn1 = kn2; kn2 = a_; const int b_ = vpv; vpv = vcu; vcu = vnx; vnx = b_; } while (0)
    AT_DMA_K(2, kn2); AT_DMA_V(1, vnx);
    AT_KHEAD(kc); AT_SB();
    AT_QKM(kc); AT_SM(true);
    AT_STEP_WAIT(0); AT_ROT();
    for (int t = 1; t < NT; ++t) {
        if (t + 2 < NT) AT_DMA_K(t + 2, kn2);
        if (t + 1 < NT) AT_DMA_V(t + 1, vnx);
        AT_VHEAD(vpv); AT_KHEAD(kc); AT_SB();
        AT_PVM(vpv); AT_QKM(kc);
        AT_SM(false);
        AT_STEP_WAIT(t); AT_ROT();
    }
    AT_VHEAD(vpv); AT_SB(); AT_PVM(vpv);
    { auto rr = __builtin_amdgcn_permlane32_swap(__float_as_uint(l), __float_as_uint(l), false, false); l = __uint_as_float(rr[0]) + __uint_as_float(rr[1]); }
    o0 = oa; o1 = ob; lsum = l;
#undef AT_DMA_K
#undef AT_DMA_V
#undef AT_SB
#undef AT_KRD
#undef AT_KHEAD
#undef AT_VF
#undef AT_VHEAD
#undef AT_QKM
#undef AT_PVM
#undef AT_SM
#undef AT_STEP_WAIT
#undef AT_ROT
}
__device__ __forceinline__ void normalise(LAS unsigned char* lds, int tid, f32x16& o0, f32x16& o1, float lsum) {
    const int lane = tid & 63, r32 = lane & 31, hi = lane >> 5; const int wid = __builtin_amdgcn_readfirstlane(tid >> 6);
    LAS float* wsf = (LAS float*)(lds + LDS_WS) + wid * 64;
    if (hi == 0) wsf[32 + r32] = 1.0f / lsum; LDS_WAIT();
#pragma unroll
    for (int r = 0; r < 16; ++r) { const float g = wsf[32 + crow(r, hi)]; o0[r] *= g; o1[r] *= g; }
    LDS_WAIT();
}
}

struct AttnUnitId { int kind, seq, head, qb; };
__device__ __forceinline__ bool attn_unit_at(int i, int G, int bid, AttnUnitId& u) {
    const long L = (long)i * G + bid; if (L >= 2560) return false; int o = (int)L;
    int kind, longs, nh;
    if (o < 512) { kind = 0; longs = 1; nh = 4; } else if (o < 1024) { kind = 0; longs = 0; nh = 4; o -= 512; } else if (o < 1792) { kind = 1; longs = 1; nh = 6; o -= 1024; } else { kind = 1; longs = 0; nh = 6; o -= 1792; }
    const int nqb = longs ? 16 : 8;
    int pair, qb;
    if (G == 256) { const int rnd = o >> 8, b = o & 255, x = b & 7, c = b >> 3;
        const int ppr = 32 / nqb; pair = x + 8 * (rnd * ppr + c / nqb); qb = c % nqb; }
    else { pair = o / nqb; qb = o % nqb; }
    u.kind = kind; u.head = pair % nh; const int sq = pair / nh; u.seq = longs ? 16 + sq : sq; u.qb = qb; return true;
}
__device__ __forceinline__ void attn_ab_phase(Frame& F, const Args& a, int layer, int kmask = 3) {
    const bf16_t* H = (const bf16_t*)(F.ws + WS_H); const bf16_t* QB = (const bf16_t*)(F.ws + WS_QB); const bf16_t* KVB = (const bf16_t*)(F.ws + WS_KVB);
    bf16_t* MIX = (bf16_t*)(F.ws + WS_MIX);
    const int wid = F.wave;
    float lam, lam_init;
    { const float* lv = a.diff_lambda + layer * 128; float d1 = 0.f, d2 = 0.f;
      for (int i = 0; i < 32; ++i) { d1 += lv[i] * lv[32 + i]; d2 += lv[64 + i] * lv[96 + i]; }
      lam_init = 0.8f - 0.6f * expf(-0.3f * (float)layer); lam = expf(d1) - expf(d2) + lam_init;
      lam = __uint_as_float(__builtin_amdgcn_readfirstlane(__float_as_uint(lam))); lam_init = __uint_as_float(__builtin_amdgcn_readfirstlane(__float_as_uint(lam_init))); }
    AttnUnitId u;
    for (int i = 0; attn_unit_at(i, F.G, F.bid, u); ++i) {
        if (!((kmask >> u.kind) & 1)) continue;
        int tid = F.tid; asm volatile("" : "+v"(tid)); const int lane = tid & 63, r32 = lane & 31, hi = lane >> 5;
        const int len = (u.seq < 16) ? 2048 : 4096, base = (u.seq < 16) ? u.seq * 2048 : NTOK_P + (u.seq - 16) * 4096, NT = len / 64;
        const int m0 = base + u.qb * 256 + wid * 32;
        LAS bf16_t* sb = (LAS bf16_t*)(F.lds + at::LDS_OST + wid * 8192);
        LAS float* sf = (LAS float*)sb;
        if (u.kind == 0) {
            f32x16 q0, q1; float ls;
            { f32x16 p0, p1; const at::Src ks{H + (size_t)base * HP + HC_AK + u.head * 64, HP}, vs{H + (size_t)base * HP + HC_AV + u.head * 64, HP};
              at::stream<2, 4, 0>(F.lds, tid, H + (size_t)(m0 + r32) * HP + HC_AQ + u.head * 64, ks, ks, vs, NT, p0, p1, ls); at::normalise(F.lds, tid, p0, p1, ls);
#pragma unroll
              for (int r = 0; r < 16; ++r) { const int row = crow(r, hi); sf[row * 64 + r32] = p0[r]; sf[row * 64 + 32 + r32] = p1[r]; }
              AT_WAIT_BAR(0); }
            { const at::Src ks{H + (size_t)base * HP + HC_AK + u.head * 64 + 32, HP}, vs{H + (size_t)base * HP + HC_AV + u.head * 64, HP};
              at::stream<2, 4, 0>(F.lds, tid, H + (size_t)(m0 + r32) * HP + HC_AQ + u.head * 64 + 32, ks, ks, vs, NT, q0, q1, ls); at::normalise(F.lds, tid, q0, q1, ls); }
            float xa[16], xb[16];
#pragma unroll
            for (int r = 0; r < 16; ++r) { const int row = crow(r, hi); xa[r] = sf[row * 64 + r32] - lam * q0[r]; xb[r] = sf[row * 64 + 32 + r32] - lam * q1[r]; }
            LDS_WAIT();
            const float* sg = a.diff_subln + layer * 64; const float g0 = sg[r32] * (1.0f - lam_init), g1 = sg[32 + r32] * (1.0f - lam_init);
#pragma unroll
            for (int r = 0; r < 16; ++r) { const float x0 = xa[r], x1 = xb[r]; float ss = x0 * x0 + x1 * x1;
                ss += shx<1>(ss); ss += shx<2>(ss); ss += shx<4>(ss); ss += shx<8>(ss); ss += shx<16>(ss);
                const float rs = 1.0f / sqrtf(ss * (1.0f / 64.0f) + RMS_EPS); const int row = crow(r, hi);
                sb[row * 64 + r32] = (bf16_t)f2bf(x0 * rs * g0); sb[row * 64 + 32 + r32] = (bf16_t)f2bf(x1 * rs * g1); }
            LDS_WAIT();
#pragma unroll
            for (int it = 0; it < 4; ++it) { const int row = it * 8 + (lane >> 3), ch = lane & 7; *(u32x4*)(MIX + (size_t)(m0 + row) * DM + MIX_A + u.head * 64 + ch * 8) = *(const LAS u32x4*)(sb + row * 64 + ch * 8); }
        } else {
            f32x16 p0, p1; float ls;
            const at::Src k0{KVB + (size_t)base * KVP + u.head * 128, KVP}, k1{H + (size_t)base * HP + HC_KROPE, HP}, vs{KVB + (size_t)base * KVP + u.head * 128 + 64, KVP};
            at::stream<6, 8, 4>(F.lds, tid, QB + (size_t)(m0 + r32) * QBP + u.head * 96, k0, k1, vs, NT, p0, p1, ls); at::normalise(F.lds, tid, p0, p1, ls);
#pragma unroll
            for (int r = 0; r < 16; ++r) { const int row = crow(r, hi); sb[row * 64 + r32] = (bf16_t)f2bf(p0[r]); sb[row * 64 + 32 + r32] = (bf16_t)f2bf(p1[r]); }
            LDS_WAIT();
#pragma unroll
            for (int it = 0; it < 4; ++it) { const int row = it * 8 + (lane >> 3), ch = lane & 7; *(u32x4*)(MIX + (size_t)(m0 + row) * DM + MIX_B + u.head * 64 + ch * 8) = *(const LAS u32x4*)(sb + row * 64 + ch * 8); }
        }
        AT_WAIT_BAR(0);
    }
}

struct ListRows { const int* list; int seg0, cnt; __device__ __forceinline__ int src(int m) const { const int r = m - seg0; return (r < cnt) ? (list[r] >> 1) : 0; } };
__device__ __forceinline__ void moe_segments(Frame& F, int layer, LAS int* seg) {
    if (F.tid == 0) { int acc = 0; for (int e = 0; e < NEXP; ++e) { const int c = (int)__hip_atomic_load(F.ctl + CW_CNT + layer * 64 + e, RLX_AGENT); seg[e] = acc; seg[33 + e] = c; acc += (c + 255) & ~255; } seg[32] = acc; }
    __syncthreads();
}
__device__ __forceinline__ int seg_find(const LAS int* seg, int row) { int e = 0;
#pragma unroll
    for (int s = 16; s > 0; s >>= 1) if (seg[e + s] <= row) e += s;
    return e; }
__device__ __forceinline__ void moe_up_simple(Frame& F, int layer) {
    LAS int* seg = (LAS int*)(F.lds + RING_BYTES); moe_segments(F, layer, seg);
    const bf16_t* XB = (const bf16_t*)(F.ws + WS_XB); const bf16_t* W13 = (const bf16_t*)(F.ws + WS_W13); const int* list = (const int*)(F.ws + WS_LIST);
    const EpiHid E{(bf16_t*)(F.ws + WS_HID)};
    const int items = (seg[32] / 32) * 16;
    for (int it = F.gw; it < items; it += F.NGW) { const int mt = it >> 4, ct = it & 15, m0 = mt * 32, e = seg_find(seg, m0), c0 = ct * 32;
        const ListRows RM{list + (size_t)e * LIST_CAP, seg[e], seg[33 + e]};
        const bf16_t* Bg = W13 + (size_t)e * 1024 * 1024 + (size_t)((c0 >> 7) * 256 + (c0 & 127)) * 1024;
        sg_tile(XB, DM, Bg, Bg + (size_t)128 * 1024, 1024, 1024, m0, c0, E, RM, F.lane); }
    __syncthreads();
}
__device__ __forceinline__ void moe_down_simple(Frame& F, int layer) {
    LAS int* seg = (LAS int*)(F.lds + RING_BYTES); moe_segments(F, layer, seg);
    const bf16_t* HID = (const bf16_t*)(F.ws + WS_HID); const bf16_t* W2 = (const bf16_t*)(F.ws + WS_W2); const int* list = (const int*)(F.ws + WS_LIST);
    const int items = (seg[32] / 32) * 16;
    for (int it = F.gw; it < items; it += F.NGW) { const int mt = it >> 4, ct = it & 15, m0 = mt * 32, e = seg_find(seg, m0), c0 = ct * 64;
        const EpiY E{(bf16_t*)(F.ws + WS_YB), (const float*)(F.ws + WS_TW), list + (size_t)e * LIST_CAP, seg[e], seg[33 + e]};
        const bf16_t* B0 = W2 + (size_t)e * 1024 * 512 + (size_t)c0 * 512;
        sg_tile(HID, DEXP, B0, B0 + (size_t)32 * 512, 512, 512, m0, c0, E, IdRows(), F.lane); }
    __syncthreads();
}


struct MoeUpSched {
    const char* XB; const char* W13; const LAS int* seg; const int* list; int nM, G, c;
    __device__ __forceinline__ bool next(int i, pg8::Unit& u) const { if (!pg8::order_next(i, G, c, nM, 4, u.pm, u.pn)) return false; u.e = __builtin_amdgcn_readfirstlane(seg_find(seg, u.pm * 256)); u.a = XB; u.b = W13 + ((size_t)u.e * 1024 + (size_t)u.pn * 256) * 2048; return true; }
    __device__ __forceinline__ unsigned arow(const pg8::Unit& u, int r) const { const int rr = u.pm * 256 + r - __builtin_amdgcn_readfirstlane(seg[u.e]); return (rr < __builtin_amdgcn_readfirstlane(seg[33 + u.e])) ? (unsigned)(list[(size_t)u.e * LIST_CAP + rr] >> 1) : 0u; }
};
struct MoeDownSched {
    const char* HID; const char* W2; const LAS int* seg; int nM, G, c;
    __device__ __forceinline__ bool next(int i, pg8::Unit& u) const { if (!pg8::order_next(i, G, c, nM, 4, u.pm, u.pn)) return false; u.e = __builtin_amdgcn_readfirstlane(seg_find(seg, u.pm * 256)); u.a = HID + (size_t)u.pm * 256 * DEXP * 2; u.b = W2 + ((size_t)u.e * 1024 + (size_t)u.pn * 256) * 1024; return true; }
    __device__ __forceinline__ unsigned arow(const pg8::Unit&, int) const { return 0u; }
};
__device__ __forceinline__ void moe_up_opt(Frame& F, int layer) {
    LAS int* seg = (LAS int*)(F.lds + RING_BYTES); moe_segments(F, layer, seg);
    const MoeUpSched S{(const char*)(F.ws + WS_XB), (const char*)(F.ws + WS_W13), seg, (const int*)(F.ws + WS_LIST), __builtin_amdgcn_readfirstlane(seg[32]) / 256, F.G, F.bid};
    const EpiHid E{(bf16_t*)(F.ws + WS_HID)};
    pg8::gemm_phase<EpiHid, MoeUpSched, true, true>(F.lds, F.tid, 1024, DM, S, E);
    __syncthreads();
}
__device__ __forceinline__ void moe_down_opt(Frame& F, int layer) {
    LAS int* seg = (LAS int*)(F.lds + RING_BYTES); moe_segments(F, layer, seg);
    const MoeDownSched S{(const char*)(F.ws + WS_HID), (const char*)(F.ws + WS_W2), seg, __builtin_amdgcn_readfirstlane(seg[32]) / 256, F.G, F.bid};
    const EpiYO E{(bf16_t*)(F.ws + WS_YB), (const float*)(F.ws + WS_TW), (const int*)(F.ws + WS_LIST), seg};
    pg8::gemm_phase<EpiYO, MoeDownSched, false, false>(F.lds, F.tid, DEXP, DEXP, S, E);
    __syncthreads();
}
template <class Epi>
__device__ __forceinline__ void og_phase(Frame& F, const bf16_t* A, int lda, const bf16_t* Bt, int M, int N, int K, const Epi& E) {
    pg8::DenseSched S; S.init(A, lda, Bt, M, N, K, F.G, F.bid);
    pg8::gemm_phase<Epi, pg8::DenseSched, false, false>(F.lds, F.tid, K, lda, S, E);
}

constexpr int PH_PER_LAYER = 9, N_PHASES = 1 + DEPTH * PH_PER_LAYER;
__global__ void __launch_bounds__(NTHREADS, 2) fwd(Args args) {
    extern __shared__ __attribute__((aligned(16))) unsigned char lds[];
    Frame F;
    F.lds = (LAS unsigned char*)lds; F.ldsg = lds;
    F.tid = threadIdx.x; F.lane = F.tid & 63; F.wave = __builtin_amdgcn_readfirstlane(F.tid >> 6);
    F.G = gridDim.x; F.bid = blockIdx.x; F.gw = blockIdx.x * NWAVES + F.wave; F.NGW = F.G * NWAVES;
    F.ws = args.ws; F.ctl = (gu32*)(args.ws + WS_CTL);
    volatile LAS unsigned* MISC = (volatile LAS unsigned*)(F.lds + MISC_OFF);
    for (int u = F.tid; u < (LDS_BYTES - RING_BYTES) / 4; u += NTHREADS) ((LAS unsigned*)(F.lds + RING_BYTES))[u] = 0u;
    __syncthreads();
    XcdBarrier bar; bar.bar = (unsigned*)(F.ctl + CW_BAR); bar.x = 0; bar.st = nullptr;
    if (args.use_bar) bar = xcd_barrier_post((unsigned*)(F.ctl + CW_BAR), MISC + 8);
    const int lo = args.ph_lo, hi = args.ph_hi;
#ifndef PH_MASK
#define PH_MASK 0x3ff
#endif
#define IN(k) (lo <= (k) && (k) < hi && (launder(F), true))
#define SEAM(k) do { if (lo <= (k) && (k) + 1 < hi) xcd_barrier(bar); } while (0)
    if ((PH_MASK & 1) && IN(0)) { p0_prologue(F, args);
#ifdef PROBE_DUP_P0
        launder(F); p0_prologue(F, args);
#endif
    }
    SEAM(0);
    for (int layer = 0; layer < DEPTH; ++layer) {
        const int pb = 1 + layer * PH_PER_LAYER;
        if ((PH_MASK & (2 << 0)) && IN(pb + 0)) {   bf16_t* H = (bf16_t*)(F.ws + WS_H);
            const EpiH E{H, (const float2*)(F.ws + WS_ROPE32), (const float2*)(F.ws + WS_ROPE64)};
#if OPT_GEMM
            og_phase(F, (const bf16_t*)(F.ws + WS_XB), DM, (const bf16_t*)(F.ws + WS_WIN) + (size_t)layer * 2560 * 1024, NTOK, 2560, 1024, E);
#ifdef PROBE_DUP_GEMM
            launder(F); og_phase(F, (const bf16_t*)(F.ws + WS_XB), DM, (const bf16_t*)(F.ws + WS_WIN) + (size_t)layer * 2560 * 1024, NTOK, 2560, 1024, E);
#endif
#else
            sg_phase(F, (const bf16_t*)(F.ws + WS_XB), DM, (const bf16_t*)(F.ws + WS_WIN) + (size_t)layer * 2560 * 1024, 1024, NTOK, 2560, 1024, E);
#endif
        }
        SEAM(pb + 0);
        if ((PH_MASK & (2 << 1)) && IN(pb + 1)) { rowstat_pass(F); cstat_phase(F);
#ifdef PROBE_DUP_CSTAT
            launder(F); rowstat_pass(F); cstat_phase(F);
#endif
        }
        SEAM(pb + 1);
        if ((PH_MASK & (2 << 2)) && IN(pb + 2)) {
            bf16_t* H = (bf16_t*)(F.ws + WS_H);
            const EpiUQ Eq{(bf16_t*)(F.ws + WS_QB), (const float*)(F.ws + WS_RSTD), (const float2*)(F.ws + WS_ROPE32)};
#if OPT_GEMM
            og_phase(F, H + HC_CQ_LAT, HP, (const bf16_t*)(F.ws + WS_WUQ) + (size_t)layer * 768 * 256, NTOK, 768, 256, Eq);
            launder(F);
#else
            sg_phase(F, H + HC_CQ_LAT, HP, (const bf16_t*)(F.ws + WS_WUQ) + (size_t)layer * 768 * 256, 256, NTOK, 768, 256, Eq);
#endif
            const EpiUKV Ek{(bf16_t*)(F.ws + WS_KVB), (const float*)(F.ws + WS_RSTD)};
#if OPT_GEMM
            og_phase(F, H + HC_CKV, HP, (const bf16_t*)(F.ws + WS_WUKV) + (size_t)layer * 768 * 256, NTOK, 768, 256, Ek);
#ifdef PROBE_DUP_UP
            launder(F); og_phase(F, H + HC_CQ_LAT, HP, (const bf16_t*)(F.ws + WS_WUQ) + (size_t)layer * 768 * 256, NTOK, 768, 256, Eq);
            launder(F); og_phase(F, H + HC_CKV, HP, (const bf16_t*)(F.ws + WS_WUKV) + (size_t)layer * 768 * 256, NTOK, 768, 256, Ek);
#endif
#else
            sg_phase(F, H + HC_CKV, HP, (const bf16_t*)(F.ws + WS_WUKV) + (size_t)layer * 768 * 256, 256, NTOK, 768, 256, Ek);
#endif
        }
        SEAM(pb + 2);
        if ((PH_MASK & (2 << 3)) && IN(pb + 3)) {
#if OPT_ATTN
            attn_ab_phase(F, args, layer); launder(F);
#ifdef PROBE_DUP_ATTN
            attn_ab_phase(F, args, layer, PROBE_DUP_ATTN); launder(F);
#endif
            sattn_phase(F, args, layer, 10);
#ifdef PROBE_DUP_CFIN
            launder(F); sattn_phase(F, args, layer, 10);
#endif
#else
            sattn_phase(F, args, layer, 0);
#endif
        }
        SEAM(pb + 3);
        if ((PH_MASK & (2 << 4)) && IN(pb + 4)) {
            const EpiRes E{args.out};
#if OPT_GEMM
            og_phase(F, (const bf16_t*)(F.ws + WS_MIX), DM, (const bf16_t*)(F.ws + WS_WOUT) + (size_t)layer * 1024 * 1024, NTOK, 1024, 1024, E);
#else
            sg_phase(F, (const bf16_t*)(F.ws + WS_MIX), DM, (const bf16_t*)(F.ws + WS_WOUT) + (size_t)layer * 1024 * 1024, 1024, NTOK, 1024, 1024, E);
#endif
        }
        SEAM(pb + 4);
        if ((PH_MASK & (2 << 5)) && IN(pb + 5)) { ln1_route_pass(F, args, layer); moe_convert(F, args, layer);
#ifdef PROBE_DUP_CONV
            launder(F); moe_convert(F, args, layer);
#endif
        }
        SEAM(pb + 5);
#if OPT_GEMM
        if ((PH_MASK & (2 << 6)) && IN(pb + 6)) { moe_up_opt(F, layer);
#ifdef PROBE_DUP_MOE
            launder(F); moe_up_opt(F, layer);
#endif
        }
#else
        if ((PH_MASK & (2 << 6)) && IN(pb + 6)) { moe_up_simple(F, layer); }
#endif
        SEAM(pb + 6);
#if OPT_GEMM
        if ((PH_MASK & (2 << 7)) && IN(pb + 7)) { moe_down_opt(F, layer);
#ifdef PROBE_DUP_MOE
            launder(F); moe_down_opt(F, layer);
#endif
        }
#else
        if ((PH_MASK & (2 << 7)) && IN(pb + 7)) { moe_down_simple(F, layer); }
#endif
        SEAM(pb + 7);
        if ((PH_MASK & (2 << 8)) && IN(pb + 8)) { ln2_pass(F, args, layer); }
        SEAM(pb + 8);
    }
#undef IN
#undef SEAM
}

extern "C" void kernel_launch(void* const* d_in, const int* in_sizes, int n_in, void* d_out, int out_size, void* d_ws, size_t ws_size, hipStream_t stream) {
    static int grid = 0;
    if (grid == 0) {
        if (n_in != 19 || out_size != NTOK * DM || ws_size < WS_END) { fprintf(stderr, "kernel_launch: unexpected shapes (n_in %d out %d ws %zu)\n", n_in, out_size, ws_size); grid = -1; return; }
        int dev = 0, cus = 0, per_cu = 0;
        if (hipGetDevice(&dev) != hipSuccess || hipDeviceGetAttribute(&cus, hipDeviceAttributeMultiprocessorCount, dev) != hipSuccess) { grid = -1; return; }
        if (hipFuncSetAttribute((const void*)fwd, hipFuncAttributeMaxDynamicSharedMemorySize, LDS_BYTES) != hipSuccess) { grid = -1; return; }
        if (hipOccupancyMaxActiveBlocksPerMultiprocessor(&per_cu, (const void*)fwd, NTHREADS, LDS_BYTES) != hipSuccess || per_cu < 1) { fprintf(stderr, "kernel_launch: occupancy query says %d\n", per_cu); }
        (void)hipGetLastError();
        grid = cus;
    }
    if (grid < 0) return;
    if (hipMemsetAsync((char*)d_ws + WS_CTL, 0, CTL_ZERO_BYTES, stream) != hipSuccess) return;
    Args a{};
    a.x_prompt = (const float*)d_in[0]; a.x_sample = (const float*)d_in[1]; a.w_in = (const float*)d_in[2]; a.diff_lambda = (const float*)d_in[3]; a.diff_subln = (const float*)d_in[4];
    a.mla_q_norm = (const float*)d_in[5]; a.mla_w_uq = (const float*)d_in[6]; a.mla_kv_norm = (const float*)d_in[7]; a.mla_w_ukv = (const float*)d_in[8]; a.w_out = (const float*)d_in[9];
    a.ln1_g = (const float*)d_in[10]; a.ln1_b = (const float*)d_in[11]; a.moe_w_coarse = (const float*)d_in[12]; a.moe_w_fine = (const float*)d_in[13];
    a.moe_w1 = (const float*)d_in[14]; a.moe_w3 = (const float*)d_in[15]; a.moe_w2 = (const float*)d_in[16]; a.ln2_g = (const float*)d_in[17]; a.ln2_b = (const float*)d_in[18];
    a.out = (float*)d_out; a.ws = (unsigned char*)d_ws; a.pad = 0;
#if MK_ONE_LAUNCH
    a.ph_lo = 0; a.ph_hi = N_PHASES; a.use_bar = 1;
    hipLaunchKernelGGL(fwd, dim3(grid), dim3(NTHREADS), LDS_BYTES, stream, a);
#else
    for (int p = 0; p < N_PHASES; ++p) { a.ph_lo = p; a.ph_hi = p + 1; a.use_bar = 0; hipLaunchKernelGGL(fwd, dim3(grid), dim3(NTHREADS), LDS_BYTES, stream, a); }
#endif
}
```

Measured before the change: 11.96 ms.

## Fold LN1 into LN2 pass, read inputs directly, restructure attention K loads

```diff
diff --git a/kernel.hip b/kernel.hip
--- a/kernel.hip
+++ b/kernel.hip
@@ -234,7 +234,7 @@
     for (int m = F.gw; m < NTOK; m += F.NGW) {
         const float* src = (m < NTOK_P) ? a.x_prompt + (size_t)m * DM : a.x_sample + (size_t)(m - NTOK_P) * DM;
 #pragma unroll
-        for (int j = 0; j < 4; ++j) { const f32x4 v = *((const f32x4*)src + F.lane + 64 * j); *((f32x4*)(a.out + (size_t)m * DM) + F.lane + 64 * j) = v;
+        for (int j = 0; j < 4; ++j) { const f32x4 v = *((const f32x4*)src + F.lane + 64 * j);
             u32x2 w; w.x = pk2(v.x, v.y); w.y = pk2(v.z, v.w); *((u32x2*)(XB + (size_t)m * DM) + F.lane + 64 * j) = w; }
     }
 }
@@ -301,9 +301,12 @@
 };
 struct EpiRes {
     static constexpr bool PERM = false;
-    float* X;
+    float* X; const float* xp; const float* xs; float* D;
     template <class U> __device__ __forceinline__ void put4(const U&, int row, int col, f32x4 v) const { put4(row, col, v); }
-    __device__ __forceinline__ void put4(int row, int col, f32x4 v) const { f32x4* p = (f32x4*)(X + (size_t)row * DM + col); *p = *p * DN_ALPHA + v; }
+    __device__ __forceinline__ void put4(int row, int col, f32x4 v) const {
+        const f32x4* p = (const f32x4*)(X + (size_t)row * DM + col);
+        const f32x4 r = xp ? *(const f32x4*)(((row < NTOK_P) ? xp + (size_t)row * DM : xs + (size_t)(row - NTOK_P) * DM) + col) : *p;
+        *(f32x4*)(D + (size_t)row * DM + col) = r * DN_ALPHA + v; }
     __device__ __forceinline__ void put(int row, int c0, int cc, f32x4 v0, f32x4 v1) const { put4(row, c0 + cc, v0); put4(row, c0 + 32 + cc, v1); }
 };
 __device__ __forceinline__ float silu_f(float x) { return x / (1.0f + __expf(-x)); }
@@ -478,7 +481,7 @@
                 for (int bj = 0; bj < 2; ++bj) {
                     if constexpr (Epi::PERM) E.put8(u, row, u.pn * BM + bj * HALF + wc * 32 + 8 * fq, acc[ai][bj][m][0], acc[ai][bj][m][1]);
                     else { E.put4(u, row, u.pn * BM + bj * HALF + wc * 32 + 4 * fq, acc[ai][bj][m][0]); E.put4(u, row, u.pn * BM + bj * HALF + wc * 32 + 16 + 4 * fq, acc[ai][bj][m][1]); } }
-                asm volatile("" ::: "memory"); }
+            }
     }
 };
 template <class Epi> struct EpiApply<Epi, true> {
@@ -487,7 +490,7 @@
         for (int ai = 0; ai < 2; ++ai)
 #pragma unroll
             for (int m = 0; m < 4; ++m) { const int row = u.pm * BM + ai * HALF + wr * 64 + m * 16 + fr;
-                E.putp8(u, row, u.pn * HALF + wc * 32 + 8 * fq, acc[ai][0][m][0], acc[ai][0][m][1], acc[ai][1][m][0], acc[ai][1][m][1]); asm volatile("" ::: "memory"); }
+                E.putp8(u, row, u.pn * HALF + wc * 32 + 8 * fq, acc[ai][0][m][0], acc[ai][0][m][1], acc[ai][1][m][0], acc[ai][1][m][1]); }
     }
 };
 }
@@ -524,7 +527,7 @@
 #pragma unroll
     for (int i = 0; i < 4; ++i) v[i] = __uint_as_float(__builtin_amdgcn_readlane(__float_as_uint(c), ((i >> 1) & 1) * 32 + (i & 1) * 16));
 }
-__device__ __forceinline__ void ln1_route_pass(Frame& F, const Args& a, int layer) {
+__device__ __forceinline__ void ln1_route_pass(Frame& F, const Args& a, int layer, float* dstf = nullptr) {
     bf16_t* XB = (bf16_t*)(F.ws + WS_XB); float* tw = (float*)(F.ws + WS_TW); int* list = (int*)(F.ws + WS_LIST);
     const float* g = a.ln1_g + layer * DM; const float* bb = a.ln1_b + layer * DM;
     const float* wc = a.moe_w_coarse + (size_t)layer * DM * 4; const float* wf = a.moe_w_fine + (size_t)layer * 4 * DM * 8;
@@ -553,7 +556,6 @@
             for (int j = 0; j < 4; ++j) vn[rr][j] = *((const f32x4*)(a.out + (size_t)mm * DM) + F.lane + 64 * j); } }
 #pragma unroll
       for (int rr = 0; rr < 2; ++rr) { const int m = m0 + rr * F.NGW; if (m < NTOK) {
-        float* xr = a.out + (size_t)m * DM;
         f32x4 v[4]; float s = 0.f;
 #pragma unroll
         for (int j = 0; j < 4; ++j) { v[j] = vc[rr][j]; s += (v[j].x + v[j].y) + (v[j].z + v[j].w); }
@@ -564,7 +566,7 @@
         float cl[4] = {0.f, 0.f, 0.f, 0.f};
 #pragma unroll
         for (int j = 0; j < 4; ++j) { const int c = 4 * F.lane + 256 * j; const f32x4 gg = *(const f32x4*)(g + c), bv = *(const f32x4*)(bb + c); v[j] = v[j] * rs * gg + bv;
-            *((f32x4*)xr + F.lane + 64 * j) = v[j]; u32x2 w; w.x = pk2(v[j].x, v[j].y); w.y = pk2(v[j].z, v[j].w); *((u32x2*)(XB + (size_t)m * DM) + F.lane + 64 * j) = w;
+            u32x2 w; w.x = pk2(v[j].x, v[j].y); w.y = pk2(v[j].z, v[j].w); *((u32x2*)(XB + (size_t)m * DM) + F.lane + 64 * j) = w;
 #pragma unroll
             for (int e = 0; e < 4; ++e) { const f32x4 w4 = wcr[j][e]; const float xe = v[j][e]; cl[0] += xe * w4.x; cl[1] += xe * w4.y; cl[2] += xe * w4.z; cl[3] += xe * w4.w; } }
         red4(cl, F.lane);
@@ -591,7 +593,7 @@
 #pragma unroll
         for (int e = 0; e < 8; ++e) if (e != i0 && fl[e] > v1) { v1 = fl[e]; i1 = e; }
         const float e1 = __expf(v1 - v0), w0 = pg / (1.0f + e1), w1 = pg * e1 / (1.0f + e1);
-        if (F.lane < 2) { const int e = grp * 8 + (F.lane == 0 ? i0 : i1); const int a_id = 2 * m + F.lane;
+        if (F.lane < 2 && !dstf) { const int e = grp * 8 + (F.lane == 0 ? i0 : i1); const int a_id = 2 * m + F.lane;
             const unsigned pos = __hip_atomic_fetch_add(F.ctl + CW_CNT + layer * 64 + e, 1u, RLX_AGENT);
             list[(size_t)e * LIST_CAP + pos] = a_id; tw[a_id] = (F.lane == 0) ? w0 : w1; }
           } }
@@ -600,7 +602,7 @@
 }
 __device__ __forceinline__ void ln2_pass(Frame& F, const Args& a, int layer) {
     bf16_t* XB = (bf16_t*)(F.ws + WS_XB); const bf16_t* YB = (const bf16_t*)(F.ws + WS_YB);
-    const float* g = a.ln2_g + layer * DM; const float* bb = a.ln2_b + layer * DM;
+    const float* g = a.ln2_g + layer * DM; const float* bb = a.ln2_b + layer * DM; const float* g1 = a.ln1_g + layer * DM; const float* b1 = a.ln1_b + layer * DM;
     f32x4 xn[2][4]; u32x2 pn[2][4], qn[2][4];
 #define LN2_LOAD(rr, mm) do { const bf16_t* y0_ = YB + (size_t)(2 * (mm)) * DM; _Pragma("unroll") for (int j = 0; j < 4; ++j) { xn[rr][j] = *((const f32x4*)(a.out + (size_t)(mm) * DM) + F.lane + 64 * j); \
         pn[rr][j] = *((const u32x2*)y0_ + F.lane + 64 * j); qn[rr][j] = *((const u32x2*)(y0_ + DM) + F.lane + 64 * j); } } while (0)
@@ -618,6 +620,15 @@
         for (int rr = 0; rr < 2; ++rr) { const int m = m0 + rr * F.NGW; if (m < NTOK) {
             float* xr = a.out + (size_t)m * DM;
             f32x4 v[4]; float s = 0.f;
+            { float s1 = 0.f;
+#pragma unroll
+              for (int j = 0; j < 4; ++j) { v[j] = xc[rr][j]; s1 += (v[j].x + v[j].y) + (v[j].z + v[j].w); }
+              const float mean1 = wave_sum(s1) * (1.f / DM); float q1 = 0.f;
+#pragma unroll
+              for (int j = 0; j < 4; ++j) { v[j] = v[j] - mean1; q1 += (v[j].x * v[j].x + v[j].y * v[j].y) + (v[j].z * v[j].z + v[j].w * v[j].w); }
+              const float rs1 = 1.f / sqrtf(wave_sum(q1) * (1.f / DM) + LN_EPS);
+#pragma unroll
+              for (int j = 0; j < 4; ++j) { const int c = 4 * F.lane + 256 * j; xc[rr][j] = v[j] * rs1 * *(const f32x4*)(g1 + c) + *(const f32x4*)(b1 + c); } }
 #pragma unroll
             for (int j = 0; j < 4; ++j) { v[j] = xc[rr][j] * DN_ALPHA; const u32x2 p = pc[rr][j], q = qc[rr][j];
                 v[j].x += bf2f(p.x & 0xffff) + bf2f(q.x & 0xffff); v[j].y += bf2f(p.x >> 16) + bf2f(q.x >> 16); v[j].z += bf2f(p.y & 0xffff) + bf2f(q.y & 0xffff); v[j].w += bf2f(p.y >> 16) + bf2f(q.y >> 16);
@@ -817,18 +828,29 @@
 template <int NC, int NK0, int NK1>
 __device__ __forceinline__ void stream(LAS unsigned char* lds, int tid, const bf16_t* qrow, Src k0, Src k1, Src vs, int NT, f32x16& o0, f32x16& o1, float& lsum) {
     asm volatile("" : "+v"(tid));
-    constexpr int SLOTK = 2 * NC * 1024, NDMA = (NK1 > 0) ? 3 : 2;
+    constexpr int SLOTK = 2 * NC * 1024;
     const int lane = tid & 63, r32 = lane & 31, hi = lane >> 5; const int wid = __builtin_amdgcn_readfirstlane(tid >> 6);
     const unsigned lds0 = (unsigned)(uintptr_t)lds;
     LAS float* wsf = (LAS float*)(lds + LDS_WS) + wid * 64;
-    const bf16_t* ksA = k0.p + (long)lane * k0.pitch + (wid % NK0) * 8;
-    const bf16_t* ksB = (NK1 > 0) ? k1.p + (long)lane * k1.pitch + (wid % (NK1 > 0 ? NK1 : 1)) * 8 : k0.p;
+    constexpr int P0 = NK0 * 16;
+    const bool hasA = (NK0 == 8) || (wid < 4), hasB = (NK1 > 0) && (wid < 4);
+    const int pA = (NK0 == 8) ? wid : (wid & 3);
+    const int rowA = (NK0 == 8) ? pA * 8 + (lane >> 3) : pA * 16 + (lane >> 2);
+    const int chA = (NK0 == 8) ? ((lane & 7) ^ ((lane >> 3) & 7)) : ((lane & 3) ^ ((lane >> 4) & 3));
+    const bf16_t* ksA = k0.p + (long)rowA * k0.pitch + chA * 8;
+    const int rowB = (wid & 3) * 16 + (lane >> 2), chB = (lane & 3) ^ ((lane >> 4) & 3);
+    const bf16_t* ksB = (NK1 > 0) ? k1.p + (long)rowB * k1.pitch + chB * 8 : k0.p;
     const bf16_t* vsp = vs.p + (long)(16 * (wid & 3) + (lane >> 2)) * vs.pitch + (wid >> 2) * 32 + (lane & 3) * 8;
-    const unsigned kdA = lds0 + LDS_K + (wid % NK0) * 1024, kdB = lds0 + LDS_K + (NK0 + (wid % (NK1 > 0 ? NK1 : 1))) * 1024, vd = lds0 + LDS_V + wid * 1024;
+    const unsigned kdA = lds0 + LDS_K + pA * 1024, kdB = lds0 + LDS_K + (NK0 + (wid & 3)) * 1024, vd = lds0 + LDS_V + wid * 1024;
     const long ktA = 64 * k0.pitch, ktB = 64 * k1.pitch, vt = 64 * vs.pitch;
-#define AT_DMA_K(t, slot) do { glds16(ksA + (long)(t) * ktA, (unsigned)__builtin_amdgcn_readfirstlane(kdA + (slot) * SLOTK)); if (NK1 > 0) glds16(ksB + (long)(t) * ktB, (unsigned)__builtin_amdgcn_readfirstlane(kdB + (slot) * SLOTK)); } while (0)
+    const int nd = (hasA ? 1 : 0) + (hasB ? 1 : 0) + 1;
+#define AT_DMA_K(t, slot) do { if (hasA) glds16(ksA + (long)(t) * ktA, (unsigned)__builtin_amdgcn_readfirstlane(kdA + (slot) * SLOTK)); if (hasB) glds16(ksB + (long)(t) * ktB, (unsigned)__builtin_amdgcn_readfirstlane(kdB + (slot) * SLOTK)); } while (0)
 #define AT_DMA_V(t, slot) glds16(vsp + (long)(t) * vt, (unsigned)__builtin_amdgcn_readfirstlane(vd + (slot) * VSLOT))
-    const lds_cptr kp0 = (lds_cptr)lds + LDS_K + hi * 1024 + r32 * 16;
+    lds_cptr kb[NC];
+#pragma unroll
+    for (int d0 = 0; d0 < NC; ++d0) { const int c = 2 * d0 + hi;
+        if (2 * d0 < NK0) kb[d0] = (lds_cptr)lds + LDS_K + r32 * P0 + ((NK0 == 8) ? (c ^ (r32 & 7)) : (c ^ ((r32 >> 2) & 3))) * 16;
+        else kb[d0] = (lds_cptr)lds + LDS_K + NK0 * 1024 + r32 * 64 + ((c - NK0) ^ ((r32 >> 2) & 3)) * 16; }
     const lds_cptr vp0 = (lds_cptr)lds + LDS_V + ((lane >> 4) & 1) * 32 + (lane & 3) * 8 + (4 * hi + ((lane & 15) >> 2)) * 64;
     AT_DMA_K(0, 0); AT_DMA_V(0, 0); if (NT > 1) AT_DMA_K(1, 1);
     bf16x8 qr[NC];
@@ -850,11 +872,11 @@
     int kc = 0, kn1 = 1, kn2 = 2, vpv = 2, vcu = 0, vnx = 1;
     bf16x8 kf[2 * NC], vf[8];
 #define AT_SB() __builtin_amdgcn_sched_barrier(0)
-#define AT_KRD(kp_, d0) do { kf[2 * (d0)] = *(const LAS bf16x8*)((kp_) + (d0) * 2048); kf[2 * (d0) + 1] = *(const LAS bf16x8*)((kp_) + (d0) * 2048 + 512); if (QLDS) qr[d0] = *(const LAS bf16x8*)(qb + (d0) * 1024); } while (0)
-#define AT_KHEAD(slot) do { const lds_cptr kp_ = kp0 + (slot) * SLOTK; AT_KRD(kp_, 0); } while (0)
+#define AT_KRD(so_, d0) do { kf[2 * (d0)] = *(const LAS bf16x8*)(kb[d0] + (so_)); kf[2 * (d0) + 1] = *(const LAS bf16x8*)(kb[d0] + (so_) + 32 * ((2 * (d0) < NK0) ? P0 : 64)); if (QLDS) qr[d0] = *(const LAS bf16x8*)(qb + (d0) * 1024); } while (0)
+#define AT_KHEAD(slot) do { const int kp_ = (slot) * SLOTK; AT_KRD(kp_, 0); } while (0)
 #define AT_VF(i) ({ const s16x4 lo_ = vtr(vp_ + (((i) >> 2) * 4096 + ((i) & 3) * 1024)), hi_ = vtr(vp_ + (((i) >> 2) * 4096 + ((i) & 3) * 1024 + 512)); (bf16x8){lo_[0], lo_[1], lo_[2], lo_[3], hi_[0], hi_[1], hi_[2], hi_[3]}; })
 #define AT_VHEAD(slot) do { const lds_cptr vp_ = vp0 + (slot) * VSLOT; vf[0] = AT_VF(0); vf[4] = AT_VF(4); } while (0)
-#define AT_QKM(slot) do { const lds_cptr kp_ = kp0 + (slot) * SLOTK; \
+#define AT_QKM(slot) do { const int kp_ = (slot) * SLOTK; \
         _Pragma("unroll") for (int d0 = 0; d0 < NC; ++d0) { if (d0 + 1 < NC) AT_KRD(kp_, d0 + 1); \
             if (d0 == 0) { S0 = MFMA32(kf[0], qr[0], negm); S1 = MFMA32(kf[1], qr[0], negm); } else { S0 = MFMA32(kf[2 * d0], qr[d0], S0); S1 = MFMA32(kf[2 * d0 + 1], qr[d0], S1); } AT_SB(); } } while (0)
 #define AT_PVM(slot) do { const lds_cptr vp_ = vp0 + (slot) * VSLOT; \
@@ -862,27 +884,40 @@
         vf[2] = AT_VF(2); vf[6] = AT_VF(6); oa = MFMA32(__builtin_bit_cast(bf16x8, pw1), vf[1], oa); ob = MFMA32(__builtin_bit_cast(bf16x8, pw1), vf[5], ob); AT_SB(); \
         vf[3] = AT_VF(3); vf[7] = AT_VF(7); oa = MFMA32(__builtin_bit_cast(bf16x8, pw2), vf[2], oa); ob = MFMA32(__builtin_bit_cast(bf16x8, pw2), vf[6], ob); AT_SB(); \
         oa = MFMA32(__builtin_bit_cast(bf16x8, pw3), vf[3], oa); ob = MFMA32(__builtin_bit_cast(bf16x8, pw3), vf[7], ob); AT_SB(); } while (0)
-#define AT_SM(first) do { const float rm_ = rowmax(S0, S1); \
+    bool resc = false; u32x4 qw0, qw1, qw2, qw3; float sacc = 0.f;
+#define AT_PIN(x) asm volatile("" : "+v"(x))
+#define AT_DECIDE(first) do { const float rm_ = rowmax(S0, S1); resc = false; \
         if ((first) || __any(rm_ > THR)) { const float dl_ = (first) ? rm_ : __builtin_fmaxf(rm_, 0.f); mhat += dl_; \
             _Pragma("unroll") for (int r = 0; r < 16; ++r) { S0[r] -= dl_; S1[r] -= dl_; negm[r] = -mhat; } asm volatile("" : "+v"(negm)); \
-            if (!(first)) { const float f_ = fast_exp2(-dl_); l *= f_; if (hi == 0) wsf[r32] = f_; LDS_WAIT(); \
-                _Pragma("unroll") for (int r = 0; r < 16; ++r) { const float g_ = wsf[crow(r, hi)]; oa[r] *= g_; ob[r] *= g_; } LDS_WAIT(); } } \
-        float sacc_ = 0.f; \
-        _Pragma("unroll") for (int r = 0; r < 16; ++r) { S0[r] = fast_exp2(S0[r]); S1[r] = fast_exp2(S1[r]); sacc_ += S0[r] + S1[r]; } l += sacc_; \
-        pw0 = (u32x4){cvtpk(S0[0], S0[1]), cvtpk(S0[2], S0[3]), cvtpk(S0[4], S0[5]), cvtpk(S0[6], S0[7])}; pw1 = (u32x4){cvtpk(S0[8], S0[9]), cvtpk(S0[10], S0[11]), cvtpk(S0[12], S0[13]), cvtpk(S0[14], S0[15])}; \
-        pw2 = (u32x4){cvtpk(S1[0], S1[1]), cvtpk(S1[2], S1[3]), cvtpk(S1[4], S1[5]), cvtpk(S1[6], S1[7])}; pw3 = (u32x4){cvtpk(S1[8], S1[9]), cvtpk(S1[10], S1[11]), cvtpk(S1[12], S1[13]), cvtpk(S1[14], S1[15])}; } while (0)
-#define AT_STEP_WAIT(t) do { if ((t) + 2 < NT) { if (NDMA == 3) AT_WAIT_BAR(3); else AT_WAIT_BAR(2); } else AT_WAIT_BAR(0); } while (0)
+            if (!(first)) { const float f_ = fast_exp2(-dl_); l *= f_; if (hi == 0) wsf[r32] = f_; resc = true; } } } while (0)
+#define AT_RESC() do { if (resc) { LDS_WAIT(); \
+        _Pragma("unroll") for (int r = 0; r < 16; ++r) { const float g_ = wsf[crow(r, hi)]; oa[r] *= g_; ob[r] *= g_; } LDS_WAIT(); } } while (0)
+#define AT_EXP8(S, b, Q) do { \
+        _Pragma("unroll") for (int r = 0; r < 8; ++r) S[(b) + r] = fast_exp2(S[(b) + r]); \
+        sacc += (S[(b)] + S[(b) + 1]) + (S[(b) + 2] + S[(b) + 3]); sacc += (S[(b) + 4] + S[(b) + 5]) + (S[(b) + 6] + S[(b) + 7]); \
+        Q = (u32x4){cvtpk(S[(b)], S[(b) + 1]), cvtpk(S[(b) + 2], S[(b) + 3]), cvtpk(S[(b) + 4], S[(b) + 5]), cvtpk(S[(b) + 6], S[(b) + 7])}; AT_PIN(Q); AT_PIN(sacc); } while (0)
+#define AT_EXPALL() do { sacc = 0.f; AT_EXP8(S0, 0, qw0); AT_EXP8(S0, 8, qw1); AT_EXP8(S1, 0, qw2); AT_EXP8(S1, 8, qw3); l += sacc; pw0 = qw0; pw1 = qw1; pw2 = qw2; pw3 = qw3; } while (0)
+#define AT_PV_EXP(slot) do { const lds_cptr vp_ = vp0 + (slot) * VSLOT; sacc = 0.f; \
+        vf[1] = AT_VF(1); vf[5] = AT_VF(5); oa = MFMA32(__builtin_bit_cast(bf16x8, pw0), vf[0], oa); ob = MFMA32(__builtin_bit_cast(bf16x8, pw0), vf[4], ob); AT_EXP8(S0, 0, qw0); AT_SB(); \
+        vf[2] = AT_VF(2); vf[6] = AT_VF(6); oa = MFMA32(__builtin_bit_cast(bf16x8, pw1), vf[1], oa); ob = MFMA32(__builtin_bit_cast(bf16x8, pw1), vf[5], ob); AT_EXP8(S0, 8, qw1); AT_SB(); \
+        vf[3] = AT_VF(3); vf[7] = AT_VF(7); oa = MFMA32(__builtin_bit_cast(bf16x8, pw2), vf[2], oa); ob = MFMA32(__builtin_bit_cast(bf16x8, pw2), vf[6], ob); AT_EXP8(S1, 0, qw2); AT_SB(); \
+        oa = MFMA32(__builtin_bit_cast(bf16x8, pw3), vf[3], oa); ob = MFMA32(__builtin_bit_cast(bf16x8, pw3), vf[7], ob); AT_EXP8(S1, 8, qw3); AT_SB(); \
+        l += sacc; } while (0)
+#define AT_STEP_WAIT(t) do { if ((t) + 2 < NT) { if (nd == 3) AT_WAIT_BAR(3); else if (nd == 2) AT_WAIT_BAR(2); else AT_WAIT_BAR(1); } else AT_WAIT_BAR(0); } while (0)
 #define AT_ROT() do { const int a_ = kc; kc = kn1; kn1 = kn2; kn2 = a_; const int b_ = vpv; vpv = vcu; vcu = vnx; vnx = b_; } while (0)
     AT_DMA_K(2, kn2); AT_DMA_V(1, vnx);
     AT_KHEAD(kc); AT_SB();
-    AT_QKM(kc); AT_SM(true);
+    AT_QKM(kc); AT_DECIDE(true); AT_EXPALL();
     AT_STEP_WAIT(0); AT_ROT();
     for (int t = 1; t < NT; ++t) {
         if (t + 2 < NT) AT_DMA_K(t + 2, kn2);
         if (t + 1 < NT) AT_DMA_V(t + 1, vnx);
-        AT_VHEAD(vpv); AT_KHEAD(kc); AT_SB();
-        AT_PVM(vpv); AT_QKM(kc);
-        AT_SM(false);
+        AT_KHEAD(kc); AT_VHEAD(vpv); AT_SB();
+        AT_QKM(kc);
+        AT_DECIDE(false); AT_SB();
+        AT_PV_EXP(vpv);
+        AT_RESC();
+        pw0 = qw0; pw1 = qw1; pw2 = qw2; pw3 = qw3;
         AT_STEP_WAIT(t); AT_ROT();
     }
     AT_VHEAD(vpv); AT_SB(); AT_PVM(vpv);
@@ -897,7 +932,12 @@
 #undef AT_VHEAD
 #undef AT_QKM
 #undef AT_PVM
-#undef AT_SM
+#undef AT_PIN
+#undef AT_DECIDE
+#undef AT_RESC
+#undef AT_EXP8
+#undef AT_EXPALL
+#undef AT_PV_EXP
 #undef AT_STEP_WAIT
 #undef AT_ROT
 }
@@ -1120,7 +1160,11 @@
         }
         SEAM(pb + 3);
         if ((PH_MASK & (2 << 4)) && IN(pb + 4)) {
-            const EpiRes E{args.out};
+#ifdef PROBE_DUP_WOUT
+            { const EpiRes E0{args.out, layer == 0 ? args.x_prompt : nullptr, args.x_sample, (float*)(F.ws + WS_H)};
+              og_phase(F, (const bf16_t*)(F.ws + WS_MIX), DM, (const bf16_t*)(F.ws + WS_WOUT) + (size_t)layer * 1024 * 1024, NTOK, 1024, 1024, E0); launder(F); }
+#endif
+            const EpiRes E{args.out, layer == 0 ? args.x_prompt : nullptr, args.x_sample, args.out};
 #if OPT_GEMM
             og_phase(F, (const bf16_t*)(F.ws + WS_MIX), DM, (const bf16_t*)(F.ws + WS_WOUT) + (size_t)layer * 1024 * 1024, NTOK, 1024, 1024, E);
 #else
@@ -1128,7 +1172,11 @@
 #endif
         }
         SEAM(pb + 4);
-        if ((PH_MASK & (2 << 5)) && IN(pb + 5)) { ln1_route_pass(F, args, layer); moe_convert(F, args, layer);
+        if ((PH_MASK & (2 << 5)) && IN(pb + 5)) {
+#ifdef PROBE_DUP_LN1
+            ln1_route_pass(F, args, layer, (float*)(F.ws + WS_H)); launder(F);
+#endif
+            ln1_route_pass(F, args, layer); moe_convert(F, args, layer);
 #ifdef PROBE_DUP_CONV
             launder(F); moe_convert(F, args, layer);
 #endif
```

Result: no change. 11.95 ms (-0.1%).
